# Kernel tuning notes

Hardware: AMD Instinct MI355X
Metric: run time of the kernel (lower is better)

The kernel has to match this reference:

```python
"""One inference step (prompt group + sample group) of a 1-layer hybrid decoder trunk.

Layer (sandwich RMSNorm around both sub-layers):
  xn = RMSNorm_pre(x); h = xn @ w_in  (single combined input projection, columns split into
       [q_attn | k_attn | v_attn | q_ret | k_ret | v_ret | ret_gate | merge_gate_attn | merge_gate_ret])
  branch A: sliding-window (128) grouped-query attention, 8 q heads / 2 kv heads, head_dim 64,
            partial rotary (theta 5e5) on the first 16 dims of each head, learned per-head sinks,
            computed in banded 128-query blocks (each block reads itself + previous block).
  branch B: multi-scale retention (RetNet), 4 heads, key dim 128, value dim 256,
            decay gamma_h = 1 - 2^(-5-h), RetNet rotary on q/k, chunkwise-recurrent form,
            per-head RMS group norm, swish output gate.
  each branch projected to D_MODEL, merged by per-channel sigmoid gates, then w_o.
  x = x + RMSNorm_post(mixer);  x = x + RMSNorm_post(ConvFFN(RMSNorm_pre(x)))
  ConvFFN: u = xn @ w_up (2*D_FF), causal depthwise conv (width 3) over positions,
           split -> gelu(a) * b -> @ w_down.

Inputs:
  x_prompt (BATCH, SEQ, D_MODEL), positions 0..SEQ-1
  x_sample (DEC_BATCH, DEC_SEQ, D_MODEL), positions PAST_LEN..PAST_LEN+DEC_SEQ-1
  cache_k, cache_v (DEPTH, DEC_BATCH, WINDOW, N_KV_A, HD_A): last WINDOW rotated keys / values,
      row r at position PAST_LEN-WINDOW+r
  state_ret (DEPTH, DEC_BATCH, N_HEADS_R, DK_R, DV_R): retention state after PAST_LEN tokens
  state_conv (DEPTH, DEC_BATCH, CONV_W-1, 2*D_FF): last two up-projected FFN rows
  weights with a leading DEPTH axis.
Output tuple:
  (y_prompt (BATCH,SEQ,D_MODEL), y_sample (DEC_BATCH,DEC_SEQ,D_MODEL),
   k_prompt (DEPTH,BATCH,WINDOW,N_KV_A,HD_A), v_prompt (same),
   ret_prompt (DEPTH,BATCH,N_HEADS_R,DK_R,DV_R), conv_prompt (DEPTH,BATCH,CONV_W-1,2*D_FF),
   k_sample (DEPTH,DEC_BATCH,WINDOW,N_KV_A,HD_A), v_sample (same),
   ret_sample (DEPTH,DEC_BATCH,N_HEADS_R,DK_R,DV_R), conv_sample (DEPTH,DEC_BATCH,CONV_W-1,2*D_FF))
"""
import jax, jax.numpy as jnp
from jax import lax
import numpy as np

D_MODEL = 1024
BATCH = 4
SEQ = 4096
DEPTH = 1
DEC_BATCH = 128
DEC_SEQ = 4
PAST_LEN = 16384

N_HEADS_A = 8
N_KV_A = 2
HD_A = 64
GROUP_A = N_HEADS_A // N_KV_A
WINDOW = 128
BLOCK = WINDOW
ROPE_THETA = 500000.0
ROPE_DIM = HD_A // 4
N_HEADS_R = 4
DK_R = 128
DV_R = 256
RET_CHUNK = 128
RET_THETA = 10000.0
D_FF = 3 * D_MODEL
CONV_W = 3
EPS = 1e-6
NEG_INF = -1e30

Q_A = N_HEADS_A * HD_A
KV_A = N_KV_A * HD_A
QK_R = N_HEADS_R * DK_R
V_R = N_HEADS_R * DV_R
D_IN = Q_A + 2 * KV_A + 2 * QK_R + 2 * V_R + 2 * D_MODEL


def split_points():
    sizes = [Q_A, KV_A, KV_A, QK_R, QK_R, V_R, V_R, D_MODEL, D_MODEL]
    return np.cumsum(sizes)[:-1].tolist()


def rms_norm(x, g):
    xf = x.astype(jnp.float32)
    xf = xf * lax.rsqrt(jnp.mean(xf * xf, axis=-1, keepdims=True) + EPS)
    return (xf * g.astype(jnp.float32)).astype(x.dtype)


def head_rms(x):
    return x * lax.rsqrt(jnp.mean(x * x, axis=-1, keepdims=True) + EPS)


def rope_partial(x, pos):
    half = ROPE_DIM // 2
    inv = 1.0 / (ROPE_THETA ** (jnp.arange(half, dtype=jnp.float32) / half))
    ang = pos.astype(jnp.float32)[:, None] * inv[None, :]
    cos = jnp.cos(ang)[:, None, :]
    sin = jnp.sin(ang)[:, None, :]
    xr = x[..., :ROPE_DIM].astype(jnp.float32)
    x1, x2 = xr[..., :half], xr[..., half:]
    rot = jnp.concatenate([x1 * cos - x2 * sin, x2 * cos + x1 * sin], axis=-1)
    return jnp.concatenate([rot.astype(x.dtype), x[..., ROPE_DIM:]], axis=-1)


def rope_ret(x, pos):
    ang = 1.0 / (RET_THETA ** jnp.linspace(0.0, 1.0, DK_R // 2, dtype=jnp.float32))
    ang = jnp.repeat(ang, 2)
    th = pos.astype(jnp.float32)[:, None] * ang[None, :]
    cos = jnp.cos(th)[:, None, :]
    sin = jnp.sin(th)[:, None, :]
    x1 = x[..., ::2]
    x2 = x[..., 1::2]
    rot = jnp.stack([-x2, x1], axis=-1).reshape(x.shape)
    return x * cos + rot * sin


def window_attn(q, k, v, qpos, kpos, sinks):
    B, Tq = q.shape[0], q.shape[1]
    qg = q.reshape(B, Tq, N_KV_A, GROUP_A, HD_A)
    s = jnp.einsum('bqkgd,bskd->bkgqs', qg, k).astype(jnp.float32) * (HD_A ** -0.5)
    valid = ((kpos[None, :] <= qpos[:, None])
             & (kpos[None, :] > qpos[:, None] - WINDOW)
             & (kpos[None, :] >= 0))
    s = jnp.where(valid, s, NEG_INF)
    sink = jnp.broadcast_to(sinks.astype(jnp.float32).reshape(N_KV_A, GROUP_A, 1, 1),
                            s.shape[:-1] + (1,))
    p = jax.nn.softmax(jnp.concatenate([s, sink], axis=-1), axis=-1)[..., :-1]
    o = jnp.einsum('bkgqs,bskd->bqkgd', p.astype(v.dtype), v)
    return o.reshape(B, Tq, N_HEADS_A * HD_A)


def banded_window_attn(q, k, v, pos, sinks):
    B, T = q.shape[0], q.shape[1]
    nb = T // BLOCK
    qb = q.reshape(B, nb, BLOCK, N_HEADS_A, HD_A)
    kb = k.reshape(B, nb, BLOCK, N_KV_A, HD_A)
    vb = v.reshape(B, nb, BLOCK, N_KV_A, HD_A)
    pad = ((0, 0), (1, 0), (0, 0), (0, 0), (0, 0))
    kband = jnp.concatenate([jnp.pad(kb, pad)[:, :-1], kb], axis=2)
    vband = jnp.concatenate([jnp.pad(vb, pad)[:, :-1], vb], axis=2)
    qpos = pos.reshape(nb, BLOCK)
    kpos = jnp.concatenate([qpos - BLOCK, qpos], axis=-1)
    o = jax.vmap(window_attn, in_axes=(1, 1, 1, 0, 0, None), out_axes=1)(
        qb, kband, vband, qpos, kpos, sinks)
    return o.reshape(B, T, N_HEADS_A * HD_A)


def ret_log_decay():
    return jnp.log1p(-jnp.exp2(-5.0 - jnp.arange(N_HEADS_R, dtype=jnp.float32)))


def retention_chunk(q, k, v, s0, log_g):
    L = q.shape[1]
    idx = jnp.arange(L, dtype=jnp.float32)
    diff = idx[:, None] - idx[None, :]
    dmask = jnp.where(diff >= 0, jnp.exp(log_g[:, None, None] * jnp.maximum(diff, 0.0)), 0.0)
    scores = jnp.einsum('bihd,bjhd->bhij', q, k) * dmask[None]
    inner = jnp.einsum('bhij,bjhe->bihe', scores, v)
    q_decay = jnp.exp(log_g[None, :] * (idx[:, None] + 1.0))
    cross = jnp.einsum('bihd,bhde->bihe', q, s0) * q_decay[None, :, :, None]
    k_decay = jnp.exp(log_g[None, :] * (L - 1.0 - idx[:, None]))
    s_new = (jnp.exp(log_g * L)[None, :, None, None] * s0
             + jnp.einsum('bjhd,bjhe->bhde', k * k_decay[None, :, :, None], v))
    return inner + cross, s_new


def retention(q, k, v, s0):
    B, T = q.shape[0], q.shape[1]
    c = RET_CHUNK if T % RET_CHUNK == 0 else T
    nc = T // c
    log_g = ret_log_decay()

    def to_chunks(a):
        return a.reshape((B, nc, c) + a.shape[2:]).swapaxes(0, 1)

    def step(s, qkv):
        o, s = retention_chunk(qkv[0], qkv[1], qkv[2], s, log_g)
        return s, o

    s_final, o = lax.scan(step, s0, (to_chunks(q), to_chunks(k), to_chunks(v)))
    o = o.swapaxes(0, 1).reshape(B, T, N_HEADS_R, DV_R)
    return o, s_final


def conv_ffn(xn, conv_ctx, w_up, conv_w, conv_b, w_down):
    T = xn.shape[1]
    u = xn @ w_up
    u_ext = jnp.concatenate([conv_ctx.astype(u.dtype), u], axis=1)
    c = conv_b
    for tap in range(CONV_W):
        c = c + u_ext[:, tap:tap + T] * conv_w[tap]
    a, b = jnp.split(c, 2, axis=-1)
    h = jax.nn.gelu(a, approximate=True) * b
    return h @ w_down, u_ext[:, -(CONV_W - 1):]


def trunk_layer(x, pos, ctx_k, ctx_v, ctx_pos, ret_s0, conv_ctx,
                w_in, sinks, w_a_proj, w_r_proj, w_o,
                g_pre_mix, g_post_mix, g_pre_ffn, g_post_ffn,
                w_up, conv_w, conv_b, w_down):
    B, T = x.shape[0], x.shape[1]
    xn = rms_norm(x, g_pre_mix)
    h = xn @ w_in
    q_a, k_a, v_a, q_r, k_r, v_r, gate_r, gm_a, gm_r = jnp.split(h, split_points(), axis=-1)
    q_a = rope_partial(q_a.reshape(B, T, N_HEADS_A, HD_A), pos)
    k_a = rope_partial(k_a.reshape(B, T, N_KV_A, HD_A), pos)
    v_a = v_a.reshape(B, T, N_KV_A, HD_A)
    if ctx_k is None:
        o_a = banded_window_attn(q_a, k_a, v_a, pos, sinks)
        new_k, new_v = k_a[:, -WINDOW:], v_a[:, -WINDOW:]
    else:
        k_all = jnp.concatenate([ctx_k.astype(k_a.dtype), k_a], axis=1)
        v_all = jnp.concatenate([ctx_v.astype(v_a.dtype), v_a], axis=1)
        kpos = jnp.concatenate([ctx_pos, pos])
        o_a = window_attn(q_a, k_all, v_all, pos, kpos, sinks)
        new_k, new_v = k_all[:, -WINDOW:], v_all[:, -WINDOW:]
    qr = rope_ret(q_r.reshape(B, T, N_HEADS_R, DK_R).astype(jnp.float32), pos)
    kr = rope_ret(k_r.reshape(B, T, N_HEADS_R, DK_R).astype(jnp.float32), pos) * (DK_R ** -0.5)
    vr = v_r.reshape(B, T, N_HEADS_R, DV_R).astype(jnp.float32)
    o_r, new_s = retention(qr, kr, vr, ret_s0.astype(jnp.float32))
    o_r = head_rms(o_r).reshape(B, T, V_R).astype(x.dtype)
    y_a = o_a @ w_a_proj
    y_r = (jax.nn.silu(gate_r) * o_r) @ w_r_proj
    mixed = (jax.nn.sigmoid(gm_a) * y_a + jax.nn.sigmoid(gm_r) * y_r) @ w_o
    x = x + rms_norm(mixed, g_post_mix)
    f, new_conv = conv_ffn(rms_norm(x, g_pre_ffn), conv_ctx, w_up, conv_w, conv_b, w_down)
    x = x + rms_norm(f, g_post_ffn)
    return x, new_k, new_v, new_s, new_conv


def setup_inputs(seed: int = 0) -> dict:
    key = jax.random.key(seed)
    ks = jax.random.split(key, 20)
    F2 = 2 * D_FF

    def nrm(k, shape, scale):
        return jax.random.normal(k, shape, jnp.float32) * scale

    return {
        'x_prompt': nrm(ks[0], (BATCH, SEQ, D_MODEL), 1.0),
        'x_sample': nrm(ks[1], (DEC_BATCH, DEC_SEQ, D_MODEL), 1.0),
        'cache_k': nrm(ks[2], (DEPTH, DEC_BATCH, WINDOW, N_KV_A, HD_A), 1.0),
        'cache_v': nrm(ks[3], (DEPTH, DEC_BATCH, WINDOW, N_KV_A, HD_A), 1.0),
        'state_ret': nrm(ks[4], (DEPTH, DEC_BATCH, N_HEADS_R, DK_R, DV_R), 0.3),
        'state_conv': nrm(ks[5], (DEPTH, DEC_BATCH, CONV_W - 1, F2), 1.0),
        'w_in': nrm(ks[6], (DEPTH, D_MODEL, D_IN), D_MODEL ** -0.5),
        'attn_sinks': nrm(ks[7], (DEPTH, N_HEADS_A), 0.5),
        'w_a_proj': nrm(ks[8], (DEPTH, Q_A, D_MODEL), Q_A ** -0.5),
        'w_r_proj': nrm(ks[9], (DEPTH, V_R, D_MODEL), V_R ** -0.5),
        'w_o': nrm(ks[10], (DEPTH, D_MODEL, D_MODEL), D_MODEL ** -0.5),
        'g_pre_mix': 1.0 + nrm(ks[11], (DEPTH, D_MODEL), 0.05),
        'g_post_mix': 1.0 + nrm(ks[12], (DEPTH, D_MODEL), 0.05),
        'g_pre_ffn': 1.0 + nrm(ks[13], (DEPTH, D_MODEL), 0.05),
        'g_post_ffn': 1.0 + nrm(ks[14], (DEPTH, D_MODEL), 0.05),
        'w_up': nrm(ks[15], (DEPTH, D_MODEL, F2), D_MODEL ** -0.5),
        'conv_w': nrm(ks[16], (DEPTH, CONV_W, F2), CONV_W ** -0.5),
        'conv_b': nrm(ks[17], (DEPTH, F2), 0.01),
        'w_down': nrm(ks[18], (DEPTH, D_FF, D_MODEL), D_FF ** -0.5),
    }


def reference(x_prompt, x_sample, cache_k, cache_v, state_ret, state_conv,
              w_in, attn_sinks, w_a_proj, w_r_proj, w_o,
              g_pre_mix, g_post_mix, g_pre_ffn, g_post_ffn,
              w_up, conv_w, conv_b, w_down):
    bp, tp = x_prompt.shape[0], x_prompt.shape[1]
    ts = x_sample.shape[1]
    pos_p = jnp.arange(tp, dtype=jnp.int32)
    pos_s = PAST_LEN + jnp.arange(ts, dtype=jnp.int32)
    ctx_pos = PAST_LEN - WINDOW + jnp.arange(WINDOW, dtype=jnp.int32)
    hp, hs = x_prompt, x_sample
    kp_l, vp_l, sp_l, cp_l = [], [], [], []
    ks_l, vs_l, ss_l, cs_l = [], [], [], []
    for l in range(DEPTH):
        w = (w_in[l], attn_sinks[l], w_a_proj[l], w_r_proj[l], w_o[l],
             g_pre_mix[l], g_post_mix[l], g_pre_ffn[l], g_post_ffn[l],
             w_up[l], conv_w[l], conv_b[l], w_down[l])
        ret0 = jnp.zeros((bp, N_HEADS_R, DK_R, DV_R), jnp.float32)
        conv0 = jnp.zeros((bp, CONV_W - 1, 2 * D_FF), x_prompt.dtype)
        hp, kp, vp, sp, cp = trunk_layer(hp, pos_p, None, None, None, ret0, conv0, *w)
        hs, kss, vss, sss, css = trunk_layer(hs, pos_s, cache_k[l], cache_v[l], ctx_pos,
                                             state_ret[l], state_conv[l], *w)
        kp_l.append(kp); vp_l.append(vp); sp_l.append(sp); cp_l.append(cp)
        ks_l.append(kss); vs_l.append(vss); ss_l.append(sss); cs_l.append(css)
    k_prompt = jnp.stack(kp_l)
    v_prompt = jnp.stack(vp_l)
    ret_prompt = jnp.stack(sp_l)
    conv_prompt = jnp.stack(cp_l)
    k_sample = jnp.stack(ks_l)
    v_sample = jnp.stack(vs_l)
    ret_sample = jnp.stack(ss_l)
    conv_sample = jnp.stack(cs_l)
    return (hp, hs, k_prompt, v_prompt, ret_prompt, conv_prompt,
            k_sample, v_sample, ret_sample, conv_sample)
```

## Files before the change

kernel.hip:

```cpp
#include <hip/hip_runtime.h>
#include <hip/hip_cooperative_groups.h>
#include <cstdio>
#include <cstdint>
#include <cmath>
namespace cg = cooperative_groups;
namespace pg8 {
#define PG8_LAS __attribute__((address_space(3)))
typedef unsigned short bf16_t;
typedef short bf16x8 __attribute__((ext_vector_type(8)));
typedef float f32x4 __attribute__((ext_vector_type(4)));
typedef unsigned u32x4 __attribute__((ext_vector_type(4)));
constexpr int BM = 256, BK = 64, HALF = 128, HTB = HALF * BK * 2  , STAGE_BYTES = 8 * HTB, NXCD = 8, WGM = 8;

__host__ __device__ __forceinline__ int lds_byte(int r, int c) { const int st = (r >> 4) * 2 + (c >> 5), rr = r & 15, cc = c & 31, ob = rr * 64 + cc * 2; return st * 1024 + (ob ^ (((ob >> 9) & 1) << 5)); }
__host__ __device__ __forceinline__ void stage_rc(int b, int& R, int& C) { const int st = b / 1024, sb = b % 1024, swz = sb ^ (((sb >> 9) & 1) << 5); R = (st >> 1) * 16 + swz / 64; C = (st & 1) * 32 + (swz % 64) / 2; }
__host__ __device__ __forceinline__ int perm32(int rho) { const int n = rho >> 4, i = rho & 15; return 8 * (i >> 2) + 4 * n + (i & 3); }

struct Unit { int pm, pn; };
struct Gemm { const bf16_t* A; const bf16_t* Bt; int M, N, K, lda; };

struct StaticOrder {
    int nM, nN, nwg, G, c;
    __host__ __device__ void init(int M, int N, int G_, int c_) { nM = M / BM; nN = N / BM; nwg = nM * nN; G = G_; c = c_; }
    __host__ __device__ bool next(int i, Unit& u) const {
        const long L = (long)i * G + c; if (L >= nwg) return false;
        int wgid = (int)L; { const int q = nwg / NXCD, r = nwg % NXCD, xcd = wgid % NXCD, off = wgid / NXCD; wgid = (xcd < r ? xcd * (q + 1) : r * (q + 1) + (xcd - r) * q) + off; }
        const int nig = WGM * nN, gid = wgid / nig, fm = gid * WGM, gsz = (nM - fm) < WGM ? (nM - fm) : WGM;
        u.pm = fm + ((wgid % nig) % gsz); u.pn = (wgid % nig) / gsz; return true;
    }
    __device__ __forceinline__ void a_ready(const Unit&) const {}
    __device__ __forceinline__ void done(const Unit&) const {}
};

__device__ __forceinline__ unsigned cvt_pk_bf16(float lo, float hi) { unsigned r; asm volatile("v_cvt_pk_bf16_f32 %0, %1, %2" : "=v"(r) : "v"(lo), "v"(hi)); return r; }
typedef float f32x2 __attribute__((ext_vector_type(2)));
__device__ __forceinline__ f32x2 gelu_pk(f32x2 v) {
    const f32x2 av = __builtin_elementwise_abs(v), d = av * 0.2316418882f + 1.0f;
    f32x2 t; t.x = __builtin_amdgcn_rcpf(d.x); t.y = __builtin_amdgcn_rcpf(d.y);
    f32x2 q = t * 0.5307027145f + (-0.7265760135f); q = q * t + 0.7107068705f; q = q * t + (-0.142248368f); q = q * t + 0.127414796f; q = q * t;
    const f32x2 s = (v * v) * (-0.72134752044f);
    f32x2 e; e.x = __builtin_amdgcn_exp2f(s.x); e.y = __builtin_amdgcn_exp2f(s.y);
    const f32x2 m = v * (q * e), r = v - m;
    f32x2 o; o.x = v.x < 0.f ? m.x : r.x; o.y = v.y < 0.f ? m.y : r.y; return o;
}

template <int ACT  > struct EpiBf16 {
    static constexpr bool PERM = true, AFTER_DRAIN = false; static_assert(ACT == 0 || ACT == 1, "EpiBf16: ACT is 0 (none) or 1 (gelu_pk)");
    bf16_t* O; int ldc; const float* bias; int split_cols; size_t split_stride; float scale0;
    __device__ __forceinline__ void operator()(const f32x4 (&acc)[2][2][4][2], const Unit& u, int wr, int wc, int fr, int fq) const {
        const int row0 = u.pm * BM + wr * 64 + fr; int colt = u.pn * BM; bf16_t* base = O;
        float sc = 1.f; if (split_cols) { const int t = colt / split_cols; base += (size_t)t * split_stride; colt -= t * split_cols; if (t == 0) sc = scale0; }
        const int col0 = colt + wc * 32 + 8 * fq, bcol0 = u.pn * BM + wc * 32 + 8 * fq;
        f32x4 bv[2][2];
#pragma unroll
        for (int bj = 0; bj < 2; ++bj)
#pragma unroll
            for (int n = 0; n < 2; ++n) bv[bj][n] = bias ? *(const f32x4*)(bias + bcol0 + bj * HALF + 4 * n) : (f32x4){0.f, 0.f, 0.f, 0.f};
#pragma unroll
        for (int ai = 0; ai < 2; ++ai)
#pragma unroll
            for (int m = 0; m < 4; ++m) { bf16_t* rowp = base + (size_t)(row0 + ai * HALF + m * 16) * ldc + col0;
#pragma unroll
                for (int bj = 0; bj < 2; ++bj) { f32x4 v0 = acc[ai][bj][m][0] + bv[bj][0], v1 = acc[ai][bj][m][1] + bv[bj][1];
                    if (ACT == 1) { f32x2 a = gelu_pk((f32x2){v0[0], v0[1]}), b = gelu_pk((f32x2){v0[2], v0[3]}), c = gelu_pk((f32x2){v1[0], v1[1]}), d = gelu_pk((f32x2){v1[2], v1[3]});
                        v0 = (f32x4){a.x, a.y, b.x, b.y}; v1 = (f32x4){c.x, c.y, d.x, d.y}; }
                    v0 = v0 * sc; v1 = v1 * sc; u32x4 w; w.x = cvt_pk_bf16(v0[0], v0[1]); w.y = cvt_pk_bf16(v0[2], v0[3]); w.z = cvt_pk_bf16(v1[0], v1[1]); w.w = cvt_pk_bf16(v1[2], v1[3]);
                    *(u32x4*)(rowp + bj * HALF) = w; } }
    }
};

typedef float f32x2e __attribute__((ext_vector_type(2)));
typedef unsigned u32x2e __attribute__((ext_vector_type(2)));
__device__ __forceinline__ float bf_lo(unsigned w) { return __uint_as_float(w << 16); }
__device__ __forceinline__ float bf_hi(unsigned w) { return __uint_as_float(w & 0xffff0000u); }
__device__ __forceinline__ float sigmoidf_(float x) { return __builtin_amdgcn_rcpf(1.0f + __expf(-x)); }
constexpr int E_MP = 16384, E_DIN = 5888;

struct EpiH {
    static constexpr bool PERM = true, AFTER_DRAIN = false;
    bf16_t* H; const f32x2e* tabA; const f32x2e* tabR;
    __device__ __forceinline__ void operator()(const f32x4 (&acc)[2][2][4][2], const Unit& u, int wr, int wc, int fr, int fq) const {
        const int pn = u.pn;
        const int row0 = u.pm * BM + wr * 64 + fr;
        const int colt = pn * BM + wc * 32 + 8 * fq;
#pragma unroll
        for (int ai = 0; ai < 2; ++ai)
#pragma unroll
            for (int m = 0; m < 4; ++m) {
                const int row = row0 + ai * HALF + m * 16;
                const int tp = row < E_MP ? (row & 4095) : 4096 + (row & 3);
#pragma unroll
                for (int bj = 0; bj < 2; ++bj) {
                    float v[8];
#pragma unroll
                    for (int j = 0; j < 4; ++j) { v[j] = acc[ai][bj][m][0][j]; v[4 + j] = acc[ai][bj][m][1][j]; }
                    int mode = 0; float sc = 1.f;
                    if (pn < 2) { mode = 1; sc = 0.125f; }
                    else if (pn == 2) { mode = (bj == 0) ? 1 : 0; }
                    else if (pn < 5) { mode = 2; }
                    else if (pn < 7) { mode = 2; sc = 0.08838834764831845f; }
                    if (mode == 1) {
                        const bool rot = ((wc & 1) == 0) && (fq < 2);
                        const float sgn = (fq == 0) ? -1.f : 1.f;
#pragma unroll
                        for (int j = 0; j < 8; ++j) {
                            const float partner = __shfl_xor(v[j], 16);
                            const f32x2e cs = tabA[tp * 8 + j];
                            const float o = v[j] * cs.x + sgn * partner * cs.y;
                            v[j] = (rot ? o : v[j]) * sc;
                        }
                    } else if (mode == 2) {
                        const int pi = ((bj * HALF + wc * 32 + 8 * fq) & 127) >> 1;
#pragma unroll
                        for (int p = 0; p < 4; ++p) {
                            const f32x2e cs = tabR[tp * 64 + pi + p];
                            const float x0 = v[2 * p], x1 = v[2 * p + 1];
                            v[2 * p] = (x0 * cs.x - x1 * cs.y) * sc; v[2 * p + 1] = (x1 * cs.x + x0 * cs.y) * sc;
                        }
                    }
                    u32x4 w; w.x = cvt_pk_bf16(v[0], v[1]); w.y = cvt_pk_bf16(v[2], v[3]); w.z = cvt_pk_bf16(v[4], v[5]); w.w = cvt_pk_bf16(v[6], v[7]);
                    *(u32x4*)(H + (size_t)row * E_DIN + colt + bj * HALF) = w;
                }
            }
    }
};

template <bool ADD> struct EpiGate {
    static constexpr bool PERM = true, AFTER_DRAIN = false;
    bf16_t* T; const bf16_t* gate; int ldg;
    __device__ __forceinline__ void operator()(const f32x4 (&acc)[2][2][4][2], const Unit& u, int wr, int wc, int fr, int fq) const {
        const int row0 = u.pm * BM + wr * 64 + fr, col0 = u.pn * BM + wc * 32 + 8 * fq;
#pragma unroll
        for (int ai = 0; ai < 2; ++ai)
#pragma unroll
            for (int m = 0; m < 4; ++m) {
                const int row = row0 + ai * HALF + m * 16;
#pragma unroll
                for (int bj = 0; bj < 2; ++bj) {
                    const u32x4 gw = *(const u32x4*)(gate + (size_t)row * ldg + col0 + bj * HALF);
                    bf16_t* tp = T + (size_t)row * 1024 + col0 + bj * HALF;
                    u32x4 old = (u32x4){0u, 0u, 0u, 0u}; if (ADD) old = *(const u32x4*)tp;
                    float o[8];
#pragma unroll
                    for (int j = 0; j < 4; ++j) {
                        const unsigned g2 = gw[j], o2 = old[j];
                        const float a0 = acc[ai][bj][m][j >> 1][(j & 1) * 2], a1 = acc[ai][bj][m][j >> 1][(j & 1) * 2 + 1];
                        o[2 * j] = bf_lo(o2) + sigmoidf_(bf_lo(g2)) * a0; o[2 * j + 1] = bf_hi(o2) + sigmoidf_(bf_hi(g2)) * a1;
                    }
                    u32x4 w; w.x = cvt_pk_bf16(o[0], o[1]); w.y = cvt_pk_bf16(o[2], o[3]); w.z = cvt_pk_bf16(o[4], o[5]); w.w = cvt_pk_bf16(o[6], o[7]);
                    *(u32x4*)tp = w;
                }
            }
    }
};

struct EpiF32 {
    static constexpr bool PERM = true, AFTER_DRAIN = false;
    float* O;
    __device__ __forceinline__ void operator()(const f32x4 (&acc)[2][2][4][2], const Unit& u, int wr, int wc, int fr, int fq) const {
        const int row0 = u.pm * BM + wr * 64 + fr, col0 = u.pn * BM + wc * 32 + 8 * fq;
#pragma unroll
        for (int ai = 0; ai < 2; ++ai)
#pragma unroll
            for (int m = 0; m < 4; ++m) {
                float* rp = O + (size_t)(row0 + ai * HALF + m * 16) * 1024 + col0;
#pragma unroll
                for (int bj = 0; bj < 2; ++bj) { *(f32x4*)(rp + bj * HALF) = acc[ai][bj][m][0]; *(f32x4*)(rp + bj * HALF + 4) = acc[ai][bj][m][1]; }
            }
    }
};

__device__ __forceinline__ float dpp_ror1(float x) { return __builtin_bit_cast(float, __builtin_amdgcn_update_dpp(0, __builtin_bit_cast(int, x), 0x121, 0xf, 0xf, false)); }
__device__ __forceinline__ float dpp_ror2(float x) { return __builtin_bit_cast(float, __builtin_amdgcn_update_dpp(0, __builtin_bit_cast(int, x), 0x122, 0xf, 0xf, false)); }
__device__ __forceinline__ float gelu_tanh(float x) { const float u2 = 1.5957691216057308f * (x + 0.044715f * x * x * x); return x * __builtin_amdgcn_rcpf(1.0f + __expf(-u2)); }
struct EpiUp {
    static constexpr bool PERM = true, AFTER_DRAIN = false;
    bf16_t* G; bf16_t* UH; bf16_t* US; float* conv_prompt; float* conv_sample; const float* conv_w; const float* conv_b;
    __device__ __forceinline__ void operator()(const f32x4 (&acc)[2][2][4][2], const Unit& u, int wr, int wc, int fr, int fq) const {
        const int row0 = u.pm * BM + wr * 64 + fr;
        const bool sample = u.pm >= 64;
        u32x2e keep[2][4];
#pragma unroll
        for (int n = 0; n < 2; ++n) {
            const int ch = u.pn * HALF + wc * 32 + 8 * fq + 4 * n;
            const f32x4 wa0 = *(const f32x4*)(conv_w + ch), wa1 = *(const f32x4*)(conv_w + 6144 + ch), wa2 = *(const f32x4*)(conv_w + 12288 + ch), ba = *(const f32x4*)(conv_b + ch);
            const f32x4 wb0 = *(const f32x4*)(conv_w + 3072 + ch), wb1 = *(const f32x4*)(conv_w + 6144 + 3072 + ch), wb2 = *(const f32x4*)(conv_w + 12288 + 3072 + ch), bb = *(const f32x4*)(conv_b + 3072 + ch);
#pragma unroll
            for (int ai = 0; ai < 2; ++ai)
#pragma unroll
                for (int m = 0; m < 4; ++m) {
                    const int row = row0 + ai * HALF + m * 16;
                    const f32x4 ua = acc[ai][0][m][n], ub = acc[ai][1][m][n];
                    const f32x4 pa = acc[ai][0][m > 0 ? m - 1 : 0][n], pb = acc[ai][1][m > 0 ? m - 1 : 0][n];
                    float g[4];
#pragma unroll
                    for (int rp = 0; rp < 2; ++rp) {
                        f32x2e a0v, a1v, a2v, b0v, b1v, b2v;
#pragma unroll
                        for (int e = 0; e < 2; ++e) { const int r = 2 * rp + e;
                            a0v[e] = ua[r]; b0v[e] = ub[r];
                            a1v[e] = dpp_ror1(fr == 15 ? pa[r] : ua[r]); a2v[e] = dpp_ror2(fr >= 14 ? pa[r] : ua[r]);
                            b1v[e] = dpp_ror1(fr == 15 ? pb[r] : ub[r]); b2v[e] = dpp_ror2(fr >= 14 ? pb[r] : ub[r]); }
                        const f32x2e wa0v = {wa0[2 * rp], wa0[2 * rp + 1]}, wa1v = {wa1[2 * rp], wa1[2 * rp + 1]}, wa2v = {wa2[2 * rp], wa2[2 * rp + 1]}, bav = {ba[2 * rp], ba[2 * rp + 1]};
                        const f32x2e wb0v = {wb0[2 * rp], wb0[2 * rp + 1]}, wb1v = {wb1[2 * rp], wb1[2 * rp + 1]}, wb2v = {wb2[2 * rp], wb2[2 * rp + 1]}, bbv = {bb[2 * rp], bb[2 * rp + 1]};
                        const f32x2e ca = bav + wa0v * a2v + wa1v * a1v + wa2v * a0v;
                        const f32x2e cb = bbv + wb0v * b2v + wb1v * b1v + wb2v * b0v;
                        const f32x2e u2 = ca * (ca * ca * (-0.044715f * 1.5957691216057308f * 1.4426950408889634f) + (-1.5957691216057308f * 1.4426950408889634f));
                        f32x2e den; den.x = __builtin_amdgcn_rcpf(1.0f + __builtin_amdgcn_exp2f(u2.x)); den.y = __builtin_amdgcn_rcpf(1.0f + __builtin_amdgcn_exp2f(u2.y));
                        const f32x2e gv = ca * den * cb;
                        g[2 * rp] = gv.x; g[2 * rp + 1] = gv.y;
                    }
                    if (!sample) {
                        { u32x2e w; w.x = cvt_pk_bf16(g[0], g[1]); w.y = cvt_pk_bf16(g[2], g[3]);
                          if (n == 0) keep[ai][m] = w;
                          else if (!(m == 0 && fr < 2)) { u32x4 w4; w4.x = keep[ai][m].x; w4.y = keep[ai][m].y; w4.z = w.x; w4.w = w.y; *(u32x4*)(G + (size_t)row * 3072 + ch - 4) = w4; } }
                        if ((m == 0 && fr < 2) || (m == 3 && fr >= 14)) {
                            const int hrow = (row >> 6) * 4 + ((row + 2) & 63);
                            u32x2e w; w.x = cvt_pk_bf16(ua[0], ua[1]); w.y = cvt_pk_bf16(ua[2], ua[3]); *(u32x2e*)(UH + (size_t)hrow * 6144 + ch) = w;
                            w.x = cvt_pk_bf16(ub[0], ub[1]); w.y = cvt_pk_bf16(ub[2], ub[3]); *(u32x2e*)(UH + (size_t)hrow * 6144 + 3072 + ch) = w;
                        }
                        if ((row & 4095) >= 4094) {
                            float* cp = conv_prompt + ((size_t)(row >> 12) * 2 + ((row & 4095) - 4094)) * 6144;
                            *(f32x4*)(cp + ch) = ua; *(f32x4*)(cp + 3072 + ch) = ub;
                        }
                    } else {
                        const int sr = row - E_MP;
                        u32x2e w; w.x = cvt_pk_bf16(ua[0], ua[1]); w.y = cvt_pk_bf16(ua[2], ua[3]); *(u32x2e*)(US + (size_t)sr * 6144 + ch) = w;
                        w.x = cvt_pk_bf16(ub[0], ub[1]); w.y = cvt_pk_bf16(ub[2], ub[3]); *(u32x2e*)(US + (size_t)sr * 6144 + 3072 + ch) = w;
                        if ((sr & 3) >= 2) {
                            float* cp = conv_sample + ((size_t)(sr >> 2) * 2 + ((sr & 3) - 2)) * 6144;
                            *(f32x4*)(cp + ch) = ua; *(f32x4*)(cp + 3072 + ch) = ub;
                        }
                    }
                }
        }
    }
};

template <class Epi, class Sched, bool ALIGN_EPI = false, bool SP2 = false>
__device__ __forceinline__ void gemm_phase(PG8_LAS unsigned char* lds, const Gemm g, const Sched& S, const Epi& E) {
    const int tid = threadIdx.x, wid = __builtin_amdgcn_readfirstlane(tid >> 6), lane = tid & 63, wr = wid >> 2, wc = wid & 3, fr = lane & 15, fq = lane >> 4;
    const int K = g.K, nt = K / BK, lda = g.lda;
    unsigned voffA[2], voffB[2];
#pragma unroll
    for (int i = 0; i < 2; ++i) { int R, C; stage_rc(tid * 16 + i * 8192, R, C); const int Rb = Epi::PERM ? ((R & ~31) + perm32(R & 31)) : R;
        voffA[i] = (unsigned)(R * lda + C) * 2u; voffB[i] = (unsigned)(Rb * K + C) * 2u; }
    const size_t kstep = (size_t)(BK * 2);
    const size_t hstepA = (size_t)HALF * lda * 2, hstepB = (size_t)HALF * K * 2;
    const size_t tstepA = 2 * hstepA, tstepB = 2 * hstepB;
    const unsigned ldsw = (unsigned)wid * 1024u;
    const int aoff = lds_byte(wr * 64 + fr, fq * 8), boff = lds_byte(wc * 32 + fr, fq * 8);
#define PG8_SA(b, h) (((b) * 2 + (h)) * HTB)
#define PG8_SB(b, h) ((4 + (b) * 2 + (h)) * HTB)
#define PG8_STAGE(bufoff, gbase, voff) do { _Pragma("unroll") for (int _i = 0; _i < 2; ++_i) \
        __builtin_amdgcn_global_load_lds((const unsigned*)((const char*)(gbase) + (voff)[_i]), (PG8_LAS unsigned*)(lds + (bufoff) + ldsw + _i * 8192), 16, 0, 0); } while (0)
#define PG8_LDA(dst, b, h) do { _Pragma("unroll") for (int m = 0; m < 4; ++m) _Pragma("unroll") for (int k = 0; k < 2; ++k) dst[m][k] = *(const PG8_LAS bf16x8*)(lds + PG8_SA(b, h) + aoff + m * 2048 + k * 1024); } while (0)
#define PG8_LDB(dst, b, h) do { _Pragma("unroll") for (int n = 0; n < 2; ++n) _Pragma("unroll") for (int k = 0; k < 2; ++k) dst[n][k] = *(const PG8_LAS bf16x8*)(lds + PG8_SB(b, h) + boff + n * 2048 + k * 1024); } while (0)
#define PG8_MMA(ai, bj, At, Bt) do { __builtin_amdgcn_s_setprio(1); _Pragma("unroll") for (int m = 0; m < 4; ++m) _Pragma("unroll") for (int n = 0; n < 2; ++n) _Pragma("unroll") for (int k = 0; k < 2; ++k) \
        acc[ai][bj][m][n] = __builtin_amdgcn_mfma_f32_16x16x32_bf16(Bt[n][k], At[m][k], acc[ai][bj][m][n], 0, 0, 0); __builtin_amdgcn_s_setprio(0); } while (0)
#define PG8_WAIT_V(n) asm volatile("s_waitcnt vmcnt(" #n ")" ::: "memory")
#define PG8_WAIT_L(n) asm volatile("s_waitcnt lgkmcnt(" #n ")" ::: "memory")
#define PG8_BAR __builtin_amdgcn_s_barrier()
#define PG8_SCHED __builtin_amdgcn_sched_barrier(0)
    Unit cur, nxt; int ui = 0;
    if (!S.next(0, cur)) return;
    f32x4 acc[2][2][4][2];
#pragma unroll
    for (int a = 0; a < 2; ++a)
#pragma unroll
        for (int b = 0; b < 2; ++b)
#pragma unroll
            for (int m = 0; m < 4; ++m)
#pragma unroll
                for (int n = 0; n < 2; ++n) acc[a][b][m][n] = (f32x4){0.f, 0.f, 0.f, 0.f};
    bf16x8 At[4][2], B0[2][2], B1[2][2];
    const char* cA = (const char*)g.A + (size_t)cur.pm * tstepA; const char* cB = (const char*)g.Bt + (size_t)cur.pn * tstepB;
    S.a_ready(cur);
    if constexpr (SP2) {
        PG8_STAGE(PG8_SB(0, 0), cB, voffB); PG8_STAGE(PG8_SB(0, 1), cB + hstepB, voffB); PG8_STAGE(PG8_SA(0, 0), cA, voffA); PG8_STAGE(PG8_SA(0, 1), cA + hstepA, voffA);
        if (wr == 1) PG8_BAR;
        PG8_WAIT_V(2); PG8_BAR;
        PG8_STAGE(PG8_SB(1, 0), cB + kstep, voffB); PG8_STAGE(PG8_SA(1, 0), cA + kstep, voffA); PG8_STAGE(PG8_SB(1, 1), cB + hstepB + kstep, voffB);
        PG8_WAIT_V(6); PG8_BAR;
    } else {
        PG8_STAGE(PG8_SB(0, 0), cB, voffB); PG8_STAGE(PG8_SA(0, 0), cA, voffA); PG8_STAGE(PG8_SB(0, 1), cB + hstepB, voffB); PG8_STAGE(PG8_SA(0, 1), cA + hstepA, voffA);
        if (wr == 1) PG8_BAR;
        PG8_WAIT_V(4); PG8_BAR;
        PG8_STAGE(PG8_SB(1, 0), cB + kstep, voffB); PG8_STAGE(PG8_SA(1, 0), cA + kstep, voffA); PG8_STAGE(PG8_SB(1, 1), cB + hstepB + kstep, voffB);
        PG8_WAIT_V(6); PG8_BAR;
    }
    for (;;) {
        const bool has_next = S.next(ui + 1, nxt);
        const char* nA = has_next ? (const char*)g.A + (size_t)nxt.pm * tstepA : cA; const char* nB = has_next ? (const char*)g.Bt + (size_t)nxt.pn * tstepB : cB;
        for (int t = 0; t < nt; t += 2) {
            const bool last = (t == nt - 2);
            const char* a1 = cA + (size_t)(t + 1) * kstep;
            const char* a2 = last ? nA : cA + (size_t)(t + 2) * kstep; const char* b2 = last ? nB : cB + (size_t)(t + 2) * kstep;
            const char* a3 = a2 + kstep; const char* b3 = b2 + kstep;
            if (last && has_next) S.a_ready(nxt);
            if constexpr (SP2) {
            PG8_LDB(B0, 0, 0); PG8_LDB(B1, 0, 1); PG8_SCHED; PG8_LDA(At, 0, 0); PG8_STAGE(PG8_SA(1, 1), a1 + hstepA, voffA);
            PG8_WAIT_V(8); PG8_WAIT_L(0); PG8_BAR; PG8_MMA(0, 0, At, B0); PG8_MMA(0, 1, At, B1); PG8_BAR; PG8_SCHED;
            PG8_LDA(At, 0, 1); PG8_STAGE(PG8_SB(0, 0), b2, voffB); PG8_STAGE(PG8_SB(0, 1), b2 + hstepB, voffB); PG8_STAGE(PG8_SA(0, 0), a2, voffA);
            PG8_WAIT_V(8); PG8_WAIT_L(0); PG8_BAR; PG8_MMA(1, 0, At, B0); PG8_MMA(1, 1, At, B1); PG8_BAR; PG8_SCHED;
            PG8_LDB(B0, 1, 0); PG8_LDB(B1, 1, 1); PG8_SCHED; PG8_LDA(At, 1, 0); PG8_STAGE(PG8_SA(0, 1), a2 + hstepA, voffA);
            PG8_WAIT_V(8); PG8_WAIT_L(0); PG8_BAR; PG8_MMA(0, 0, At, B0); PG8_MMA(0, 1, At, B1); PG8_BAR; PG8_SCHED;
            PG8_LDA(At, 1, 1); PG8_STAGE(PG8_SB(1, 0), b3, voffB); PG8_STAGE(PG8_SB(1, 1), b3 + hstepB, voffB); PG8_STAGE(PG8_SA(1, 0), a3, voffA);
            PG8_WAIT_V(8); PG8_WAIT_L(0); PG8_BAR; PG8_MMA(1, 0, At, B0); PG8_MMA(1, 1, At, B1); PG8_BAR; PG8_SCHED;
            } else {
            PG8_LDB(B0, 0, 0); PG8_SCHED; PG8_LDA(At, 0, 0); PG8_STAGE(PG8_SA(1, 1), a1 + hstepA, voffA);
            PG8_WAIT_L(8); PG8_BAR; PG8_WAIT_L(0); PG8_MMA(0, 0, At, B0); PG8_BAR; PG8_SCHED;
            PG8_LDB(B1, 0, 1); PG8_STAGE(PG8_SB(0, 0), b2, voffB);
            PG8_BAR; PG8_WAIT_L(0); PG8_MMA(0, 1, At, B1); PG8_BAR;
            PG8_LDA(At, 0, 1); PG8_STAGE(PG8_SA(0, 0), a2, voffA);
            PG8_BAR; PG8_WAIT_L(0); PG8_MMA(1, 0, At, B0); PG8_BAR; PG8_SCHED;
            PG8_STAGE(PG8_SB(0, 1), b2 + hstepB, voffB);
            PG8_WAIT_V(6); PG8_BAR; PG8_MMA(1, 1, At, B1); PG8_BAR;
            PG8_LDB(B0, 1, 0); PG8_SCHED; PG8_LDA(At, 1, 0); PG8_STAGE(PG8_SA(0, 1), a2 + hstepA, voffA);
            PG8_WAIT_L(8); PG8_BAR; PG8_WAIT_L(0); PG8_MMA(0, 0, At, B0); PG8_BAR; PG8_SCHED;
            PG8_LDB(B1, 1, 1); PG8_STAGE(PG8_SB(1, 0), b3, voffB);
            PG8_BAR; PG8_WAIT_L(0); PG8_MMA(0, 1, At, B1); PG8_BAR;
            PG8_LDA(At, 1, 1); PG8_STAGE(PG8_SA(1, 0), a3, voffA);
            PG8_BAR; PG8_WAIT_L(0); PG8_MMA(1, 0, At, B0); PG8_BAR; PG8_SCHED;
            PG8_STAGE(PG8_SB(1, 1), b3 + hstepB, voffB);
            PG8_WAIT_V(6); PG8_BAR; PG8_MMA(1, 1, At, B1); PG8_BAR;
            }
        }
        if constexpr (ALIGN_EPI) { if (wr == 0) PG8_BAR; }
        if constexpr (!Epi::AFTER_DRAIN) { E(acc, cur, wr, wc, fr, fq); S.done(cur); }
        if (!has_next) break;
#pragma unroll
        for (int a = 0; a < 2; ++a)
#pragma unroll
            for (int b = 0; b < 2; ++b)
#pragma unroll
                for (int m = 0; m < 4; ++m)
#pragma unroll
                    for (int n = 0; n < 2; ++n) acc[a][b][m][n] = (f32x4){0.f, 0.f, 0.f, 0.f};
        cur = nxt; cA = nA; cB = nB; ++ui;
        if constexpr (ALIGN_EPI) { if (wr == 1) PG8_BAR; }
    }
    PG8_WAIT_V(0);
    if constexpr (!ALIGN_EPI) { if (wr == 0) PG8_BAR; }
    PG8_BAR;
    if constexpr (Epi::AFTER_DRAIN) { E.fused(acc, cur, wr, wc, fr, fq, lds, wid, lane); S.done(cur); }
#undef PG8_SA
#undef PG8_SB
#undef PG8_STAGE
#undef PG8_LDA
#undef PG8_LDB
#undef PG8_MMA
#undef PG8_WAIT_V
#undef PG8_WAIT_L
#undef PG8_BAR
#undef PG8_SCHED
}
}

#define LAS __attribute__((address_space(3)))
using pg8::bf16_t; using pg8::bf16x8; using pg8::f32x4; using pg8::u32x4;
typedef float f32x2 __attribute__((ext_vector_type(2)));
typedef unsigned u32x2 __attribute__((ext_vector_type(2)));
typedef short v4i16 __attribute__((ext_vector_type(4)));

constexpr int MP = 16384, MS = 512, M = MP + MS, D = 1024, DIN = 5888, F2 = 6144, DFF = 3072, TSEQ = 4096;
constexpr int C_QA = 0, C_KA = 512, C_VA = 640, C_QR = 768, C_KR = 1280, C_VR = 1792, C_GATE = 2816, C_GMA = 3840, C_GMR = 4864;
constexpr float EPS = 1e-6f;
constexpr int NTHREADS = 512, NWAVES = 8;
constexpr int LDS_BYTES = 147456;

constexpr size_t MiB = 1u << 20;
constexpr size_t WS_BAR = 41 * 65536;
constexpr size_t WS_TABA = 0, WS_TABR = 512 * 1024;
constexpr size_t WS_WIN = 3 * MiB;
constexpr size_t WS_WUP = WS_WIN + (size_t)DIN * D * 2;
constexpr size_t WS_WDN = WS_WUP + (size_t)F2 * D * 2;
constexpr size_t WS_XN = WS_WDN + (size_t)D * DFF * 2;
constexpr size_t WS_R1 = WS_XN + (size_t)M * D * 2;
constexpr size_t R1_G = 0, R1_F = (size_t)M * DFF * 2, R1_UH = R1_F + (size_t)M * D * 2, R1_US = R1_UH + (size_t)264 * 4 * F2 * 2, R1_X1 = R1_US + (size_t)MS * F2 * 2, R1_END = R1_X1 + (size_t)M * D * 2;
static_assert(R1_END <= (size_t)M * DIN * 2, "R1 overlay");
static_assert(WS_R1 + (size_t)M * DIN * 2 <= 256 * MiB, "ws map");
constexpr size_t O_Y = 0, O_KP = (size_t)M * D, O_VP = O_KP + 65536, O_RP = O_VP + 65536, O_CP = O_RP + 524288, O_KS = O_CP + 49152, O_VS = O_KS + 2097152, O_RS = O_VS + 2097152, O_CS = O_RS + 16777216, O_END = O_CS + 1572864;

struct Args {
    const float *x_prompt, *x_sample, *cache_k, *cache_v, *state_ret, *state_conv, *w_in, *sinks, *w_a, *w_r, *w_o, *g_pre_mix, *g_post_mix, *g_pre_ffn, *g_post_ffn, *w_up, *conv_w, *conv_b, *w_down;
    float* out; unsigned char* ws; int ph_lo, ph_hi;
};

__device__ __forceinline__ float bf2f(bf16_t h) { return __uint_as_float((unsigned)h << 16); }
__device__ __forceinline__ float bflo(unsigned w) { return __uint_as_float(w << 16); }
__device__ __forceinline__ float bfhi(unsigned w) { return __uint_as_float(w & 0xffff0000u); }
__device__ __forceinline__ unsigned pk2(float lo, float hi) { return pg8::cvt_pk_bf16(lo, hi); }
__device__ __forceinline__ float wave_sum(float v) {
#pragma unroll
    for (int o = 1; o < 64; o <<= 1) v += __shfl_xor(v, o);
    return v;
}
__device__ __forceinline__ float wave_max(float v) {
#pragma unroll
    for (int o = 1; o < 64; o <<= 1) v = fmaxf(v, __shfl_xor(v, o));
    return v;
}
__device__ __forceinline__ float ret_log2g(int h) { return log2f(1.0f - exp2f(-5.0f - (float)h)); }
__device__ __forceinline__ bf16x8 tr_pair(const LAS unsigned char* p0, const LAS unsigned char* p1) {
    const v4i16 a = __builtin_amdgcn_ds_read_tr16_b64_v4i16((LAS v4i16*)p0), b = __builtin_amdgcn_ds_read_tr16_b64_v4i16((LAS v4i16*)p1);
    return (bf16x8){a[0], a[1], a[2], a[3], b[0], b[1], b[2], b[3]};
}
__device__ __forceinline__ bf16x8 cat8(u32x2 a, u32x2 b) { const u32x4 w = {a.x, a.y, b.x, b.y}; return __builtin_bit_cast(bf16x8, w); }

__device__ __forceinline__ void p0_transpose_item(const float* W, int K, int N, bf16_t* WT, int k0, int n0, int drow0, LAS float* scr, int lane) {
    f32x4 wv[8];
#pragma unroll
    for (int i = 0; i < 8; ++i) wv[i] = *(const f32x4*)(W + (size_t)(k0 + 8 * i + (lane >> 3)) * N + n0 + 4 * (lane & 7));
#pragma unroll
    for (int i = 0; i < 8; ++i) { LAS float* d = scr + (8 * i + (lane >> 3)) * 33 + 4 * (lane & 7); d[0] = wv[i].x; d[1] = wv[i].y; d[2] = wv[i].z; d[3] = wv[i].w; }
    asm volatile("s_waitcnt lgkmcnt(0)" ::: "memory");
    const int c = lane & 7;
#pragma unroll
    for (int j = 0; j < 4; ++j) { const int n = (lane >> 3) + 8 * j; const LAS float* s = scr + (8 * c) * 33 + n;
        u32x4 o; o.x = pk2(s[0 * 33], s[1 * 33]); o.y = pk2(s[2 * 33], s[3 * 33]); o.z = pk2(s[4 * 33], s[5 * 33]); o.w = pk2(s[6 * 33], s[7 * 33]);
        *(u32x4*)(WT + (size_t)(drow0 + n) * K + k0 + 8 * c) = o; }
    asm volatile("s_waitcnt lgkmcnt(0)" ::: "memory");
}
__device__ __forceinline__ void rms_row_to_bf16(const float* xrow, const float* g, bf16_t* orow, int lane) {
    f32x4 v[4]; float s = 0.f;
#pragma unroll
    for (int j = 0; j < 4; ++j) { v[j] = *((const f32x4*)xrow + lane + 64 * j); s += (v[j].x * v[j].x + v[j].y * v[j].y) + (v[j].z * v[j].z + v[j].w * v[j].w); }
    const float rstd = rsqrtf(wave_sum(s) * (1.f / D) + EPS);
#pragma unroll
    for (int j = 0; j < 4; ++j) { const f32x4 gg = *((const f32x4*)g + lane + 64 * j);
        u32x2 w; w.x = pk2(v[j].x * rstd * gg.x, v[j].y * rstd * gg.y); w.y = pk2(v[j].z * rstd * gg.z, v[j].w * rstd * gg.w);
        *((u32x2*)orow + lane + 64 * j) = w; }
}
__device__ __forceinline__ void p0_prologue(const Args& a, LAS unsigned char* lds, int tid, int lane, int wave) {
    unsigned char* ws = a.ws;
    LAS float* scr = (LAS float*)(lds + wave * 16384);
    const int gw = blockIdx.x * NWAVES + wave, NGW = gridDim.x * NWAVES;
    bf16_t* WinT = (bf16_t*)(ws + WS_WIN); bf16_t* WupT = (bf16_t*)(ws + WS_WUP); bf16_t* WdnT = (bf16_t*)(ws + WS_WDN);
    bf16_t* WoT = (bf16_t*)(a.out + O_CS); bf16_t* WaT = WoT + 1024 * 1024; bf16_t* WrT = WaT + 1024 * 512;
    constexpr int I_IN = 16 * (DIN / 32), I_A = 8 * 32, I_R = 16 * 32, I_O = 16 * 32, I_UP = 16 * (F2 / 32), I_DN = 48 * 32;
    constexpr int NITEMS = I_IN + I_A + I_R + I_O + I_UP + I_DN;
    for (int it = gw; it < NITEMS; it += NGW) {
        int r = it;
        if (r < I_IN) { const int nb = r % (DIN / 32), kb = r / (DIN / 32); p0_transpose_item(a.w_in, D, DIN, WinT, 64 * kb, 32 * nb, 32 * nb, scr, lane); continue; } r -= I_IN;
        if (r < I_A) { const int nb = r % 32, kb = r / 32; p0_transpose_item(a.w_a, 512, D, WaT, 64 * kb, 32 * nb, 32 * nb, scr, lane); continue; } r -= I_A;
        if (r < I_R) { const int nb = r % 32, kb = r / 32; p0_transpose_item(a.w_r, D, D, WrT, 64 * kb, 32 * nb, 32 * nb, scr, lane); continue; } r -= I_R;
        if (r < I_O) { const int nb = r % 32, kb = r / 32; p0_transpose_item(a.w_o, D, D, WoT, 64 * kb, 32 * nb, 32 * nb, scr, lane); continue; } r -= I_O;
        if (r < I_UP) { const int nb = r % (F2 / 32), kb = r / (F2 / 32); const int n0 = 32 * nb;
            const int drow = n0 < DFF ? (n0 / 128) * 256 + (n0 % 128) : ((n0 - DFF) / 128) * 256 + 128 + ((n0 - DFF) % 128);
            p0_transpose_item(a.w_up, D, F2, WupT, 64 * kb, n0, drow, scr, lane); continue; } r -= I_UP;
        { const int nb = r % 32, kb = r / 32; p0_transpose_item(a.w_down, DFF, D, WdnT, 64 * kb, 32 * nb, 32 * nb, scr, lane); }
    }
    bf16_t* XN = (bf16_t*)(ws + WS_XN);
    for (int m = gw; m < M; m += NGW) { const float* xr = m < MP ? a.x_prompt + (size_t)m * D : a.x_sample + (size_t)(m - MP) * D; rms_row_to_bf16(xr, a.g_pre_mix, XN + (size_t)m * D, lane); }
    f32x2* tabA = (f32x2*)(ws + WS_TABA); f32x2* tabR = (f32x2*)(ws + WS_TABR);
    __syncthreads();
    LAS float* invs = (LAS float*)lds;
    if (tid < 72) invs[tid] = tid < 8 ? (float)(1.0 / pow(500000.0, (double)((float)tid / 8.0f))) : (float)(1.0 / pow(10000.0, (double)((float)(tid - 8) / 63.0f)));
    __syncthreads();
    const int gt = blockIdx.x * NTHREADS + tid, NGT = gridDim.x * NTHREADS;
    for (int e = gt; e < 4100 * 72; e += NGT) {
        const int tp = e / 72, i = e % 72; const int pos = tp < 4096 ? tp : 16384 + (tp - 4096);
        const float ang = (float)pos * invs[i];
        const double rev = (double)ang * 0.15915494309189535; const float fr = (float)(rev - rint(rev));
        const f32x2 cs = {__builtin_amdgcn_cosf(fr), __builtin_amdgcn_sinf(fr)};
        if (i < 8) tabA[tp * 8 + i] = cs; else tabR[tp * 64 + (i - 8)] = cs;
    }
}

__device__ __forceinline__ void attn_prompt_unit(bf16_t* H, const float* sinks, LAS unsigned char* lds, int b, int qb, int head, int tid, int lane, int wave) {
    const int g = head >> 2, fr = lane & 15, fq = lane >> 4;
    const size_t rowbase = (size_t)b * TSEQ + (size_t)qb * 128;
    LAS unsigned char* Kimg = lds; LAS unsigned char* Vimg = lds + 36864;
#pragma unroll
    for (int i = 0; i < 4; ++i) {
        const int id = tid + NTHREADS * i, kidx = id >> 3, ch = id & 7;
        u32x4 kv = {0u, 0u, 0u, 0u}, vv = {0u, 0u, 0u, 0u};
        if (qb > 0 || kidx >= 128) { const bf16_t* src = H + (rowbase - 128 + kidx) * DIN; kv = *(const u32x4*)(src + C_KA + g * 64 + ch * 8); vv = *(const u32x4*)(src + C_VA + g * 64 + ch * 8); }
        *(LAS u32x4*)(Kimg + kidx * 144 + ch * 16) = kv; *(LAS u32x4*)(Vimg + kidx * 144 + ch * 16) = vv;
    }
    const size_t qrow = rowbase + 16 * wave + fr;
    bf16x8 qf[2];
#pragma unroll
    for (int ks = 0; ks < 2; ++ks) qf[ks] = *(const bf16x8*)(H + qrow * DIN + C_QA + head * 64 + 32 * ks + 8 * fq);
    __syncthreads();
    f32x4 s[10];
#pragma unroll
    for (int nn = 0; nn < 9; ++nn) {
        s[nn] = (f32x4){0.f, 0.f, 0.f, 0.f};
        const int krow = 16 * (wave + nn) + fr;
#pragma unroll
        for (int ks = 0; ks < 2; ++ks) { const bf16x8 kf = *(const LAS bf16x8*)(Kimg + krow * 144 + (32 * ks + 8 * fq) * 2); s[nn] = __builtin_amdgcn_mfma_f32_16x16x32_bf16(kf, qf[ks], s[nn], 0, 0, 0); }
    }
    s[9] = (f32x4){0.f, 0.f, 0.f, 0.f};
    const int qi = 16 * wave + fr; const float sink = sinks[head];
    float mx = sink;
#pragma unroll
    for (int nn = 0; nn < 9; ++nn)
#pragma unroll
        for (int r = 0; r < 4; ++r) { const int kidx = 16 * (wave + nn) + 4 * fq + r; const bool valid = (kidx > qi) && (kidx <= qi + 128) && (qb > 0 || kidx >= 128);
            s[nn][r] = valid ? s[nn][r] : -1e30f; mx = fmaxf(mx, s[nn][r]); }
    mx = fmaxf(mx, __shfl_xor(mx, 16)); mx = fmaxf(mx, __shfl_xor(mx, 32));
    float sum = 0.f;
#pragma unroll
    for (int nn = 0; nn < 9; ++nn)
#pragma unroll
        for (int r = 0; r < 4; ++r) { const float p = s[nn][r] > -1e29f ? __expf(s[nn][r] - mx) : 0.f; s[nn][r] = p; sum += p; }
    sum += __shfl_xor(sum, 16); sum += __shfl_xor(sum, 32);
    sum += __expf(sink - mx);
    f32x4 o[4];
#pragma unroll
    for (int db = 0; db < 4; ++db) o[db] = (f32x4){0.f, 0.f, 0.f, 0.f};
    const int tq = (lane & 15) >> 2, tpp = lane & 3;
#pragma unroll
    for (int G = 0; G < 5; ++G) {
        const u32x4 pw = {pk2(s[2 * G][0], s[2 * G][1]), pk2(s[2 * G][2], s[2 * G][3]), pk2(s[2 * G + 1][0], s[2 * G + 1][1]), pk2(s[2 * G + 1][2], s[2 * G + 1][3])};
        const bf16x8 pf = __builtin_bit_cast(bf16x8, pw);
        int k0 = 16 * (wave + 2 * G) + 4 * fq + tq, k1 = k0 + 16; k0 = k0 > 255 ? 255 : k0; k1 = k1 > 255 ? 255 : k1;
#pragma unroll
        for (int db = 0; db < 4; ++db) {
            const int colb = (32 * (db >> 1) + 8 * tpp + 4 * (db & 1)) * 2; const bf16x8 vf = tr_pair(Vimg + k0 * 144 + colb, Vimg + k1 * 144 + colb);
            o[db] = __builtin_amdgcn_mfma_f32_16x16x32_bf16(vf, pf, o[db], 0, 0, 0);
        }
    }
    const float inv = 1.0f / sum;
#pragma unroll
    for (int dp = 0; dp < 2; ++dp) { u32x4 w; w.x = pk2(o[2 * dp][0] * inv, o[2 * dp][1] * inv); w.y = pk2(o[2 * dp][2] * inv, o[2 * dp][3] * inv); w.z = pk2(o[2 * dp + 1][0] * inv, o[2 * dp + 1][1] * inv); w.w = pk2(o[2 * dp + 1][2] * inv, o[2 * dp + 1][3] * inv);
        *(u32x4*)(H + qrow * DIN + C_QA + head * 64 + 32 * dp + 8 * fq) = w; }
    __syncthreads();
}

__device__ __forceinline__ void attn_sample_unit(const Args& a, bf16_t* H, LAS unsigned char* lds, int b, int tid, int lane, int wave) {
    const int head = wave, g = head >> 2; const size_t r0 = (size_t)MP + 4 * b;
    LAS float* qs = (LAS float*)(lds + wave * 4096); LAS float* ps = qs + 256;
#pragma unroll
    for (int t = 0; t < 4; ++t) qs[t * 64 + lane] = bf2f(H[(r0 + t) * DIN + C_QA + head * 64 + lane]);
    asm volatile("s_waitcnt lgkmcnt(0)" ::: "memory");
    float sc[3][4];
    {
        const float* kp0 = a.cache_k + ((size_t)(b * 128 + lane) * 2 + g) * 64; const float* kp1 = kp0 + (size_t)64 * 128;
        const bf16_t* kpn = H + (r0 + (lane & 3)) * DIN + C_KA + g * 64;
#pragma unroll
        for (int t = 0; t < 4; ++t) { sc[0][t] = 0.f; sc[1][t] = 0.f; sc[2][t] = 0.f; }
#pragma nounroll
        for (int hf = 0; hf < 2; ++hf) {
            f32x4 kv0[8], kv1[8]; u32x4 kw[4];
#pragma unroll
            for (int d4 = 0; d4 < 8; ++d4) { kv0[d4] = *(const f32x4*)(kp0 + 32 * hf + 4 * d4); kv1[d4] = *(const f32x4*)(kp1 + 32 * hf + 4 * d4); }
#pragma unroll
            for (int c8 = 0; c8 < 4; ++c8) kw[c8] = *(const u32x4*)(kpn + 32 * hf + 8 * c8);
#pragma unroll
            for (int d4 = 0; d4 < 8; ++d4)
#pragma unroll
                for (int e = 0; e < 4; ++e) { const int d = 4 * d4 + e; const unsigned w = kw[d >> 3][(d & 7) >> 1]; const float kn = (d & 1) ? bfhi(w) : bflo(w);
#pragma unroll
                    for (int t = 0; t < 4; ++t) { const float q = qs[t * 64 + 32 * hf + d]; sc[0][t] += q * kv0[d4][e]; sc[1][t] += q * kv1[d4][e]; sc[2][t] += q * kn; } }
        }
    }
    const float sink = a.sinks[head];
    float inv[4];
#pragma unroll
    for (int t = 0; t < 4; ++t) {
        const bool v0 = lane > t, v1 = true, v2 = (lane < 4) && (lane <= t);
        const float s0 = v0 ? sc[0][t] : -1e30f, s1 = v1 ? sc[1][t] : -1e30f, s2 = v2 ? sc[2][t] : -1e30f;
        const float mx = fmaxf(wave_max(fmaxf(fmaxf(s0, s1), s2)), sink);
        const float p0 = v0 ? __expf(s0 - mx) : 0.f, p1 = __expf(s1 - mx), p2 = v2 ? __expf(s2 - mx) : 0.f;
        const float sum = wave_sum(p0 + p1 + p2) + __expf(sink - mx);
        inv[t] = 1.0f / sum;
        ps[t * 136 + lane] = p0; ps[t * 136 + 64 + lane] = p1; if (lane < 4) ps[t * 136 + 128 + lane] = p2;
    }
    asm volatile("s_waitcnt lgkmcnt(0)" ::: "memory");
    float o0 = 0.f, o1 = 0.f, o2 = 0.f, o3 = 0.f;
    const float* vp = a.cache_v + ((size_t)(b * 128) * 2 + g) * 64 + lane;
#pragma nounroll
    for (int rb = 0; rb < 2; ++rb) {
        float vx[64];
#pragma unroll
        for (int r = 0; r < 64; ++r) vx[r] = vp[(size_t)(64 * rb + r) * 128];
#pragma unroll
        for (int r = 0; r < 64; ++r) { const int rr = 64 * rb + r; o0 += ps[0 * 136 + rr] * vx[r]; o1 += ps[1 * 136 + rr] * vx[r]; o2 += ps[2 * 136 + rr] * vx[r]; o3 += ps[3 * 136 + rr] * vx[r]; }
    }
#pragma unroll
    for (int tn = 0; tn < 4; ++tn) { const float vx = bf2f(H[(r0 + tn) * DIN + C_VA + g * 64 + lane]); o0 += ps[0 * 136 + 128 + tn] * vx; o1 += ps[1 * 136 + 128 + tn] * vx; o2 += ps[2 * 136 + 128 + tn] * vx; o3 += ps[3 * 136 + 128 + tn] * vx; }
    H[(r0 + 0) * DIN + C_QA + head * 64 + lane] = (bf16_t)(pk2(o0 * inv[0], 0.f) & 0xffffu);
    H[(r0 + 1) * DIN + C_QA + head * 64 + lane] = (bf16_t)(pk2(o1 * inv[1], 0.f) & 0xffffu);
    H[(r0 + 2) * DIN + C_QA + head * 64 + lane] = (bf16_t)(pk2(o2 * inv[2], 0.f) & 0xffffu);
    H[(r0 + 3) * DIN + C_QA + head * 64 + lane] = (bf16_t)(pk2(o3 * inv[3], 0.f) & 0xffffu);
    float* ko = a.out + O_KS + (size_t)b * 128 * 128; float* vo = a.out + O_VS + (size_t)b * 128 * 128;
    const float* ki = a.cache_k + (size_t)b * 128 * 128 + 4 * 128; const float* vi = a.cache_v + (size_t)b * 128 * 128 + 4 * 128;
    for (int i = tid; i < 124 * 32; i += NTHREADS) { ((f32x4*)ko)[i] = ((const f32x4*)ki)[i]; ((f32x4*)vo)[i] = ((const f32x4*)vi)[i]; }
    { const int t = tid >> 7, gd = tid & 127;
      ko[(size_t)(124 + t) * 128 + gd] = bf2f(H[(r0 + t) * DIN + C_KA + gd]); vo[(size_t)(124 + t) * 128 + gd] = bf2f(H[(r0 + t) * DIN + C_VA + gd]); }
}

__device__ __forceinline__ void ret_u_unit(const bf16_t* H, bf16_t* ST, LAS unsigned char* lds, int b, int c, int h, int tid, int lane, int wave) {
    const size_t rowc = (size_t)b * TSEQ + (size_t)c * 128; const float l2g = ret_log2g(h);
    LAS unsigned char* Kimg = lds; LAS unsigned char* Vimg = lds + 36864;
#pragma unroll
    for (int i = 0; i < 4; ++i) { const int id = tid + NTHREADS * i, j = id >> 4, ch = id & 15;
        const u32x4 kv = *(const u32x4*)(H + (rowc + j) * DIN + C_KR + h * 128 + ch * 8); const float kd = exp2f(l2g * (float)(127 - j));
        u32x4 w; w.x = pk2(bflo(kv.x) * kd, bfhi(kv.x) * kd); w.y = pk2(bflo(kv.y) * kd, bfhi(kv.y) * kd); w.z = pk2(bflo(kv.z) * kd, bfhi(kv.z) * kd); w.w = pk2(bflo(kv.w) * kd, bfhi(kv.w) * kd);
        *(LAS u32x4*)(Kimg + j * 288 + ch * 16) = w; }
#pragma unroll
    for (int i = 0; i < 8; ++i) { const int id = tid + NTHREADS * i, j = id >> 5, ch = id & 31;
        *(LAS u32x4*)(Vimg + j * 544 + ch * 16) = *(const u32x4*)(H + (rowc + j) * DIN + C_VR + h * 256 + ch * 8); }
    __syncthreads();
    const int fr = lane & 15, fq = lane >> 4, tq = fr >> 2, tpp = lane & 3;
    f32x4 acc[2][8];
#pragma unroll
    for (int i = 0; i < 2; ++i)
#pragma unroll
        for (int j = 0; j < 8; ++j) acc[i][j] = (f32x4){0.f, 0.f, 0.f, 0.f};
#pragma unroll
    for (int ks = 0; ks < 4; ++ks) {
        const int j0 = 32 * ks + 4 * fq + tq, j1 = j0 + 16;
        bf16x8 vf[2];
#pragma unroll
        for (int i = 0; i < 2; ++i) { const int col = 32 * wave + 8 * tpp + 4 * i; vf[i] = tr_pair(Vimg + j0 * 544 + col * 2, Vimg + j1 * 544 + col * 2); }
#pragma unroll
        for (int kb = 0; kb < 8; ++kb) { const int col = 16 * kb + 4 * tpp; const bf16x8 kf = tr_pair(Kimg + j0 * 288 + col * 2, Kimg + j1 * 288 + col * 2);
#pragma unroll
            for (int i = 0; i < 2; ++i) acc[i][kb] = __builtin_amdgcn_mfma_f32_16x16x32_bf16(vf[i], kf, acc[i][kb], 0, 0, 0); }
    }
    bf16_t* U = ST + ((size_t)(b * 32 + c) * 4 + h) * 32768;
#pragma unroll
    for (int kb = 0; kb < 8; ++kb) { u32x4 w; w.x = pk2(acc[0][kb][0], acc[0][kb][1]); w.y = pk2(acc[0][kb][2], acc[0][kb][3]); w.z = pk2(acc[1][kb][0], acc[1][kb][1]); w.w = pk2(acc[1][kb][2], acc[1][kb][3]);
        *(u32x4*)(U + (size_t)(16 * kb + fr) * 256 + 32 * wave + 8 * fq) = w; }
    __syncthreads();
}

__device__ __forceinline__ void ret_sample_unit(const Args& a, bf16_t* H, LAS unsigned char* lds, int b, int h, int tid, int lane, int wave) {
    const size_t r0 = (size_t)MP + 4 * b; const float g = 1.0f - exp2f(-5.0f - (float)h);
    LAS float* qs = (LAS float*)lds; LAS float* ks = qs + 512; LAS float* po = ks + 512; LAS float* red = po + 2048;
    const int dv = tid & 255, half = tid >> 8;
    for (int i = tid; i < 1024; i += NTHREADS) { const int which = i >> 9, t = (i >> 7) & 3, d = i & 127;
        const float v = bf2f(H[(r0 + t) * DIN + (which ? C_KR : C_QR) + h * 128 + d]); if (which) ks[t * 128 + d] = v; else qs[t * 128 + d] = v; }
    float vt[4], gt[4];
#pragma unroll
    for (int t = 0; t < 4; ++t) { vt[t] = bf2f(H[(r0 + t) * DIN + C_VR + h * 256 + dv]); gt[t] = bf2f(H[(r0 + t) * DIN + C_GATE + h * 256 + dv]); }
    float S[64];
    const float* sp = a.state_ret + ((size_t)(b * 4 + h) * 128 + 64 * half) * 256 + dv;
#pragma unroll
    for (int d = 0; d < 64; ++d) S[d] = sp[(size_t)d * 256];
    __syncthreads();
#pragma unroll
    for (int t = 0; t < 4; ++t) { float o = 0.f;
#pragma unroll
        for (int d = 0; d < 64; ++d) { S[d] = g * S[d] + ks[t * 128 + 64 * half + d] * vt[t]; o += qs[t * 128 + 64 * half + d] * S[d]; }
        po[(half * 4 + t) * 256 + dv] = o; }
    float* so = a.out + O_RS + ((size_t)(b * 4 + h) * 128 + 64 * half) * 256 + dv;
#pragma unroll
    for (int d = 0; d < 64; ++d) so[(size_t)d * 256] = S[d];
    __syncthreads();
    float ot[4];
#pragma unroll
    for (int t = 0; t < 4; ++t) { ot[t] = po[t * 256 + dv] + po[(4 + t) * 256 + dv]; const float sq = wave_sum(half == 0 ? ot[t] * ot[t] : 0.f); if (lane == 0) red[wave * 4 + t] = sq; }
    __syncthreads();
    if (half == 0) {
#pragma unroll
        for (int t = 0; t < 4; ++t) { float ss = 0.f;
#pragma unroll
            for (int w = 0; w < 8; ++w) ss += red[w * 4 + t];
            const float rstd = rsqrtf(ss * (1.f / 256.f) + EPS); const float gv = gt[t]; const float sil = gv / (1.0f + __expf(-gv));
            H[(r0 + t) * DIN + C_VR + h * 256 + dv] = (bf16_t)(pk2(ot[t] * rstd * sil, 0.f) & 0xffffu); }
    }
    __syncthreads();
}

__device__ __forceinline__ void ret_out_unit(bf16_t* H, const bf16_t* ST, LAS unsigned char* lds, int b, int c, int h, int tid, int lane, int wave) {
    const size_t rowc = (size_t)b * TSEQ + (size_t)c * 128; const float l2g = ret_log2g(h);
    LAS unsigned char* Kimg = lds; LAS unsigned char* BIG = lds + 36864;
    const int fr = lane & 15, fq = lane >> 4, tq = fr >> 2, tpp = lane & 3;
    const int qi = 16 * wave + fr; const size_t qrow = rowc + qi;
    u32x4 kreg[4], sreg[8], vreg[8]; u32x4 greg[8];
#pragma unroll
    for (int i = 0; i < 4; ++i) { const int id = tid + NTHREADS * i, j = id >> 4, ch = id & 15; kreg[i] = *(const u32x4*)(H + (rowc + j) * DIN + C_KR + h * 128 + ch * 8); }
    if (c > 0) {
        const bf16_t* S = ST + ((size_t)(b * 32 + c) * 4 + h) * 32768;
#pragma unroll
        for (int i = 0; i < 8; ++i) { const int id = tid + NTHREADS * i, dk = id >> 5, ch = id & 31; sreg[i] = *(const u32x4*)(S + (size_t)dk * 256 + ch * 8); }
    }
    bf16x8 qf[4];
#pragma unroll
    for (int ks = 0; ks < 4; ++ks) { const bf16_t* qp = H + qrow * DIN + C_QR + h * 128 + 32 * ks + 4 * fq; qf[ks] = cat8(*(const u32x2*)qp, *(const u32x2*)(qp + 16)); }
#pragma unroll
    for (int i = 0; i < 8; ++i) { const int id = tid + NTHREADS * i, j = id >> 5, ch = id & 31; vreg[i] = *(const u32x4*)(H + (rowc + j) * DIN + C_VR + h * 256 + ch * 8); }
#pragma unroll
    for (int i = 0; i < 4; ++i) { const int id = tid + NTHREADS * i, j = id >> 4, ch = id & 15; *(LAS u32x4*)(Kimg + j * 288 + ch * 16) = kreg[i]; }
    if (c > 0) {
#pragma unroll
        for (int i = 0; i < 8; ++i) { const int id = tid + NTHREADS * i, dk = id >> 5, ch = id & 31; *(LAS u32x4*)(BIG + dk * 544 + ch * 16) = sreg[i]; }
    }
    __syncthreads();
    f32x4 acc[16];
#pragma unroll
    for (int k = 0; k < 16; ++k) acc[k] = (f32x4){0.f, 0.f, 0.f, 0.f};
    if (c > 0) {
#pragma unroll
        for (int ks = 0; ks < 4; ++ks) { const int d0 = 32 * ks + 4 * fq + tq, d1 = d0 + 16;
#pragma unroll
            for (int blk = 0; blk < 16; ++blk) { const int colb = (32 * (blk >> 1) + 8 * tpp + 4 * (blk & 1)) * 2; const bf16x8 sf = tr_pair(BIG + d0 * 544 + colb, BIG + d1 * 544 + colb);
                acc[blk] = __builtin_amdgcn_mfma_f32_16x16x32_bf16(sf, qf[ks], acc[blk], 0, 0, 0); } }
        const float qd = exp2f(l2g * (float)(qi + 1));
#pragma unroll
        for (int blk = 0; blk < 16; ++blk) acc[blk] = acc[blk] * qd;
    }
    bf16x8 pf[4];
#pragma unroll
    for (int G = 0; G < 4; ++G) {
        f32x4 sc[2];
#pragma unroll
        for (int e = 0; e < 2; ++e) { const int jb = 2 * G + e; sc[e] = (f32x4){0.f, 0.f, 0.f, 0.f};
            if (jb <= wave) {
#pragma unroll
                for (int ks = 0; ks < 4; ++ks) { const LAS unsigned char* kp = Kimg + (16 * jb + fr) * 288 + (32 * ks + 4 * fq) * 2;
                    const bf16x8 kf = cat8(*(const LAS u32x2*)kp, *(const LAS u32x2*)(kp + 32)); sc[e] = __builtin_amdgcn_mfma_f32_16x16x32_bf16(kf, qf[ks], sc[e], 0, 0, 0); }
#pragma unroll
                for (int r = 0; r < 4; ++r) { const int j = 16 * jb + 4 * fq + r; sc[e][r] = (j <= qi) ? sc[e][r] * exp2f(l2g * (float)(qi - j)) : 0.f; }
            } }
        const u32x4 pw = {pk2(sc[0][0], sc[0][1]), pk2(sc[0][2], sc[0][3]), pk2(sc[1][0], sc[1][1]), pk2(sc[1][2], sc[1][3])};
        pf[G] = __builtin_bit_cast(bf16x8, pw);
    }
    __syncthreads();
#pragma unroll
    for (int i = 0; i < 8; ++i) { const int id = tid + NTHREADS * i, j = id >> 5, ch = id & 31; *(LAS u32x4*)(BIG + j * 544 + ch * 16) = vreg[i]; }
#pragma unroll
    for (int k = 0; k < 8; ++k) greg[k] = *(const u32x4*)(H + qrow * DIN + C_GATE + h * 256 + 32 * k + 8 * fq);
    __syncthreads();
#pragma unroll
    for (int G = 0; G < 4; ++G) {
        if (2 * G <= wave) { const int j0 = 32 * G + 4 * fq + tq, j1 = j0 + 16;
#pragma unroll
            for (int blk = 0; blk < 16; ++blk) { const int colb = (32 * (blk >> 1) + 8 * tpp + 4 * (blk & 1)) * 2; const bf16x8 vf = tr_pair(BIG + j0 * 544 + colb, BIG + j1 * 544 + colb);
                acc[blk] = __builtin_amdgcn_mfma_f32_16x16x32_bf16(vf, pf[G], acc[blk], 0, 0, 0); } }
    }
    float ss = 0.f;
#pragma unroll
    for (int blk = 0; blk < 16; ++blk) ss += (acc[blk][0] * acc[blk][0] + acc[blk][1] * acc[blk][1]) + (acc[blk][2] * acc[blk][2] + acc[blk][3] * acc[blk][3]);
    ss += __shfl_xor(ss, 16); ss += __shfl_xor(ss, 32);
    const float rstd = rsqrtf(ss * (1.f / 256.f) + EPS);
#pragma unroll
    for (int k = 0; k < 8; ++k) {
        const u32x4 gw = greg[k]; u32x4 w;
#pragma unroll
        for (int q = 0; q < 4; ++q) { const float g0 = bflo(gw[q]), g1 = bfhi(gw[q]); const f32x4 av = acc[2 * k + (q >> 1)];
            const float a0 = av[(2 * q) & 3], a1 = av[(2 * q + 1) & 3];
            w[q] = pk2(a0 * rstd * g0 / (1.f + __expf(-g0)), a1 * rstd * g1 / (1.f + __expf(-g1))); }
        *(u32x4*)(H + qrow * DIN + C_VR + h * 256 + 32 * k + 8 * fq) = w;
    }
    __syncthreads();
}

__device__ __forceinline__ f32x4 tail_gemm(const bf16_t* A, int lda, const bf16_t* Bt, int K, LAS unsigned char* lds, int tid, int lane, int wave, f32x4 acc) {
    const int fr = lane & 15, fq = lane >> 4, nc = K / 512;
    LAS unsigned char* Ai = lds; LAS unsigned char* Bi = lds + 33280;
    u32x4 ra[4], rb[8];
#pragma unroll
    for (int i = 0; i < 4; ++i) { const int id = tid + NTHREADS * i; ra[i] = *(const u32x4*)(A + (size_t)(id >> 6) * lda + (id & 63) * 8); }
#pragma unroll
    for (int i = 0; i < 8; ++i) { const int id = tid + NTHREADS * i; rb[i] = *(const u32x4*)(Bt + (size_t)(id >> 6) * K + (id & 63) * 8); }
#pragma nounroll
    for (int c = 0; c < nc; ++c) {
#pragma unroll
        for (int i = 0; i < 4; ++i) { const int id = tid + NTHREADS * i; *(LAS u32x4*)(Ai + (id >> 6) * 1040 + (id & 63) * 16) = ra[i]; }
#pragma unroll
        for (int i = 0; i < 8; ++i) { const int id = tid + NTHREADS * i; *(LAS u32x4*)(Bi + (id >> 6) * 1040 + (id & 63) * 16) = rb[i]; }
        __syncthreads();
        if (c + 1 < nc) {
#pragma unroll
            for (int i = 0; i < 4; ++i) { const int id = tid + NTHREADS * i; ra[i] = *(const u32x4*)(A + (size_t)(id >> 6) * lda + (c + 1) * 512 + (id & 63) * 8); }
#pragma unroll
            for (int i = 0; i < 8; ++i) { const int id = tid + NTHREADS * i; rb[i] = *(const u32x4*)(Bt + (size_t)(id >> 6) * K + (c + 1) * 512 + (id & 63) * 8); }
        }
        const LAS unsigned char* ap = Ai + (16 * (wave >> 2) + fr) * 1040 + fq * 16; const LAS unsigned char* bp = Bi + (16 * (wave & 3) + fr) * 1040 + fq * 16;
#pragma unroll
        for (int ks = 0; ks < 16; ++ks) { const bf16x8 av = *(const LAS bf16x8*)(ap + ks * 64), bv = *(const LAS bf16x8*)(bp + ks * 64); acc = __builtin_amdgcn_mfma_f32_16x16x32_bf16(bv, av, acc, 0, 0, 0); }
        __syncthreads();
    }
    return acc;
}

#define XB_TMO      128
#define XB_XCNT(j)  (256  + 64 * (j))
#define XB_XSUB(j)  (1280 + 64 * (j))
#define XB_XGEN(j)  (2304 + 64 * (j))
#define XB_TOP      3328
#define XB_TOPGEN   3392
#define XCD_BAR_WORDS 3456
#define XB_SPIN_CAP (1u << 18)

__device__ __forceinline__ unsigned xb_ld(unsigned* p)              { return __hip_atomic_load(p, __ATOMIC_RELAXED, __HIP_MEMORY_SCOPE_AGENT); }
__device__ __forceinline__ unsigned xb_add(unsigned* p, unsigned v) { return __hip_atomic_fetch_add(p, v, __ATOMIC_RELAXED, __HIP_MEMORY_SCOPE_AGENT); }
__device__ __forceinline__ unsigned xb_xcc_id() { return (unsigned)__builtin_amdgcn_s_getreg((3 << 11) | 20) & 0xFu; }
#define XB_SPIN(cond, bar) do { unsigned _sp = 0; while (cond) { __builtin_amdgcn_s_sleep(1); \
    if ((++_sp & 255u) == 0u) { if (xb_ld(&(bar)[XB_TMO])) break; if (_sp > XB_SPIN_CAP) { atomicAdd(&(bar)[XB_TMO], 1u); break; } } } } while (0)

struct XcdBarrier {
    unsigned* bar; unsigned x;
    volatile LAS unsigned* st;
};

__device__ __forceinline__ XcdBarrier xcd_barrier_post(unsigned* bar, volatile LAS unsigned* st) {
    XcdBarrier b; b.bar = bar; b.x = xb_xcc_id(); b.st = st;
    if (threadIdx.x == 0) (void)xb_add(&bar[XB_XCNT(b.x)], 1u);
    return b;
}
__device__ __forceinline__ void xcd_barrier_complete(unsigned* bar, unsigned x, unsigned& nloc, unsigned& nx) {
    const unsigned G = gridDim.x * gridDim.y * gridDim.z;
    unsigned sum, cnt, mine, sp = 0u;
    for (;;) {
        sum = 0u; cnt = 0u; mine = 0u;
#pragma unroll
        for (unsigned j = 0; j < 16; ++j) { const unsigned c = xb_ld(&bar[XB_XCNT(j)]); sum += c; cnt += (c > 0u) ? 1u : 0u; mine = (j == x) ? c : mine; }
        if (sum == G) break;
        __builtin_amdgcn_s_sleep(1);
        if ((++sp & 255u) == 0u) { if (xb_ld(&bar[XB_TMO])) break; if (sp > XB_SPIN_CAP) { atomicAdd(&bar[XB_TMO], 1u); break; } }
    }
    nloc = mine > 0u ? mine : 1u; nx = cnt > 0u ? cnt : 1u;
}

__device__ __forceinline__ void xcd_barrier(const XcdBarrier& b) {
    asm volatile("s_waitcnt vmcnt(0)" ::: "memory");
    __syncthreads();
    if (threadIdx.x == 0) {
        unsigned* bar = b.bar;
        __builtin_amdgcn_s_waitcnt(0);
        unsigned nloc = b.st[0], nx = b.st[1];
        if (nloc == 0u) { xcd_barrier_complete(bar, b.x, nloc, nx); b.st[0] = nloc; b.st[1] = nx; }
        const unsigned old = xb_add(&bar[XB_XSUB(b.x)], 1u);
        const unsigned gen = old / nloc;
        if (old + 1u == (gen + 1u) * nloc) {
            __builtin_amdgcn_fence(__ATOMIC_RELEASE, "agent");
            asm volatile("s_waitcnt vmcnt(0)" ::: "memory");
            const unsigned og = xb_add(&bar[XB_TOP], 1u);
            const unsigned tg = og / nx;
            if (og + 1u == (tg + 1u) * nx) xb_add(&bar[XB_TOPGEN], 1u);
            else XB_SPIN(xb_ld(&bar[XB_TOPGEN]) == tg, bar);
            __builtin_amdgcn_fence(__ATOMIC_ACQUIRE, "agent");
            xb_add(&bar[XB_XGEN(b.x)], 1u);
            asm volatile("s_waitcnt vmcnt(0)" ::: "memory");
        } else {
            XB_SPIN(xb_ld(&bar[XB_XGEN(b.x)]) == gen, bar);
            __builtin_amdgcn_fence(__ATOMIC_ACQUIRE, "agent");
            asm volatile("s_waitcnt vmcnt(0)" ::: "memory");
        }
    }
    __syncthreads();
}


__global__ void __launch_bounds__(NTHREADS, 2) fwd_megakernel(Args a) {
    extern __shared__ __attribute__((aligned(16))) unsigned char lds_raw[];
    LAS unsigned char* lds = (LAS unsigned char*)lds_raw;
    cg::grid_group grid = cg::this_grid();
    const int tid = threadIdx.x, lane = tid & 63, wave = __builtin_amdgcn_readfirstlane(tid >> 6);
    const int nblk = gridDim.x, blk = blockIdx.x;
    unsigned char* ws = a.ws;
    bf16_t* WinT = (bf16_t*)(ws + WS_WIN); bf16_t* WupT = (bf16_t*)(ws + WS_WUP); bf16_t* WdnT = (bf16_t*)(ws + WS_WDN);
    bf16_t* WoT = (bf16_t*)(a.out + O_CS); bf16_t* WaT = WoT + 1024 * 1024; bf16_t* WrT = WaT + 1024 * 512;
    bf16_t* XN = (bf16_t*)(ws + WS_XN); bf16_t* H = (bf16_t*)(ws + WS_R1);
    bf16_t* MIXb = (bf16_t*)(ws + WS_R1);
    bf16_t* G = (bf16_t*)(ws + WS_R1 + R1_G); bf16_t* Fb = (bf16_t*)(ws + WS_R1 + R1_F); bf16_t* X1b = (bf16_t*)(ws + WS_R1 + R1_X1); bf16_t* UH = (bf16_t*)(ws + WS_R1 + R1_UH); bf16_t* US = (bf16_t*)(ws + WS_R1 + R1_US);
    bf16_t* ST = (bf16_t*)(a.out + O_Y);
    float* Y = a.out + O_Y;
    const int lo = a.ph_lo, hi = a.ph_hi;
    volatile LAS unsigned* xst = (volatile LAS unsigned*)(lds + 131072 + 64);
    if (tid == 0) { xst[0] = 0u; xst[1] = 0u; }
    __syncthreads();
    XcdBarrier xbar; xbar.bar = (unsigned*)(ws + WS_BAR); xbar.x = 0; xbar.st = nullptr;
    if (hi - lo > 1) { xbar = xcd_barrier_post((unsigned*)(ws + WS_BAR), xst);
        grid.sync(); }
#ifndef PROBE_REP_MASK
#define PROBE_REP_MASK 0
#endif
#define IN(k) (lo <= (k) && (k) < hi)
#define REPS(k) (((PROBE_REP_MASK >> (k)) & 1) ? 2 : 1)
#define SEAM(k) do { if (IN(k) && IN((k) + 1)) xcd_barrier(xbar); } while (0)

    if (IN(0)) { p0_prologue(a, lds, tid, lane, wave); }
    SEAM(0);
    if (IN(1)) {
        pg8::Gemm g{XN, WinT, M, DIN, D, D}; pg8::StaticOrder S; S.init(M, DIN, nblk, blk);
        pg8::EpiH E{H, (const pg8::f32x2e*)(ws + WS_TABA), (const pg8::f32x2e*)(ws + WS_TABR)};
        pg8::gemm_phase<pg8::EpiH, pg8::StaticOrder, true, true>(lds, g, S, E);
    }
    SEAM(1);
    if (IN(2)) {
        for (int u = blk; u < 1024; u += nblk) { const int head = u & 7, qb = (u >> 3) & 31, b = u >> 8; attn_prompt_unit(H, a.sinks, lds, b, qb, head, tid, lane, wave); }
        for (int u = blk; u < 512; u += nblk) { const int h = u & 3, c = (u >> 2) & 31, b = u >> 7; ret_u_unit(H, ST, lds, b, c, h, tid, lane, wave); }
        for (int u = blk; u < 128; u += nblk) { attn_sample_unit(a, H, lds, u, tid, lane, wave); __syncthreads(); }
        for (int u = blk; u < 512; u += nblk) { ret_sample_unit(a, H, lds, u >> 2, u & 3, tid, lane, wave); }
        for (int e = blk * NTHREADS + tid; e < 4 * 128 * 128; e += nblk * NTHREADS) { const int gd = e & 127, r = (e >> 7) & 127, b = e >> 14; const size_t row = (size_t)b * TSEQ + TSEQ - 128 + r;
            a.out[O_KP + e] = bf2f(H[row * DIN + C_KA + gd]); a.out[O_VP + e] = bf2f(H[row * DIN + C_VA + gd]); }
    }
    SEAM(2);
    if (IN(3)) {
        for (int e4 = blk * NTHREADS + tid; e4 < 16 * 8192; e4 += nblk * NTHREADS) {
            const int bh = e4 >> 13, idx = (e4 & 8191) * 4, b = bh >> 2, h = bh & 3;
            const float gL = exp2f(128.f * ret_log2g(h));
            f32x4 S = {0.f, 0.f, 0.f, 0.f};
#pragma unroll 8
            for (int c = 0; c < 32; ++c) { bf16_t* p = ST + ((size_t)(b * 32 + c) * 4 + h) * 32768 + idx; const u32x2 uw = *(const u32x2*)p; u32x2 sw; sw.x = pk2(S.x, S.y); sw.y = pk2(S.z, S.w); *(u32x2*)p = sw;
                const f32x4 uu = {bflo(uw.x), bfhi(uw.x), bflo(uw.y), bfhi(uw.y)}; S = S * gL + uu; }
            *(f32x4*)(a.out + O_RP + (size_t)bh * 32768 + idx) = S;
        }
    }
    SEAM(3);
    if (IN(4)) {
        for (int u = blk; u < 512; u += nblk) { const int h = u & 3, c = (u >> 2) & 31, b = u >> 7; ret_out_unit(H, ST, lds, b, c, h, tid, lane, wave); }
    }
    SEAM(4);
    if (IN(5)) {
        { pg8::Gemm g{H + C_QA, WaT, MP, D, 512, DIN}; pg8::StaticOrder S; S.init(MP, D, nblk, blk);
          pg8::EpiGate<false> E{XN, H + C_GMA, DIN}; pg8::gemm_phase<pg8::EpiGate<false>, pg8::StaticOrder, true, true>(lds, g, S, E); }
        __syncthreads();
        { pg8::Gemm g{H + C_VR, WrT, MP, D, D, DIN}; pg8::StaticOrder S; S.init(MP, D, nblk, blk);
          pg8::EpiGate<true> E{XN, H + C_GMR, DIN}; pg8::gemm_phase<pg8::EpiGate<true>, pg8::StaticOrder, true, true>(lds, g, S, E); }
        for (int piece = blk; piece < 256; piece += nblk) {
            const int fr = lane & 15, fq = lane >> 4; const size_t prow = (size_t)MP + 32 * (piece >> 4); const size_t row = prow + 16 * (wave >> 2) + fr; const int pcol = 64 * (piece & 15), col0 = pcol + 16 * (wave & 3);
            const f32x4 aa = tail_gemm(H + prow * DIN + C_QA, DIN, WaT + (size_t)pcol * 512, 512, lds, tid, lane, wave, (f32x4){0.f, 0.f, 0.f, 0.f});
            const f32x4 ar = tail_gemm(H + prow * DIN + C_VR, DIN, WrT + (size_t)pcol * 1024, 1024, lds, tid, lane, wave, (f32x4){0.f, 0.f, 0.f, 0.f});
            const int cb = col0 + 4 * fq;
            const u32x2 ga = *(const u32x2*)(H + row * DIN + C_GMA + cb), gr = *(const u32x2*)(H + row * DIN + C_GMR + cb);
            u32x2 w; w.x = pk2(pg8::sigmoidf_(bflo(ga.x)) * aa[0] + pg8::sigmoidf_(bflo(gr.x)) * ar[0], pg8::sigmoidf_(bfhi(ga.x)) * aa[1] + pg8::sigmoidf_(bfhi(gr.x)) * ar[1]);
            w.y = pk2(pg8::sigmoidf_(bflo(ga.y)) * aa[2] + pg8::sigmoidf_(bflo(gr.y)) * ar[2], pg8::sigmoidf_(bfhi(ga.y)) * aa[3] + pg8::sigmoidf_(bfhi(gr.y)) * ar[3]);
            *(u32x2*)(XN + row * D + cb) = w;
        }
    }
    SEAM(5);
    if (IN(6)) {
        pg8::Gemm g{XN, WoT, MP, D, D, D}; pg8::StaticOrder S; S.init(MP, D, nblk, blk);
        pg8::EpiBf16<0> E{MIXb, D, nullptr, 0, 0, 1.f}; pg8::gemm_phase<pg8::EpiBf16<0>, pg8::StaticOrder, true, true>(lds, g, S, E);
        for (int piece = blk; piece < 256; piece += nblk) {
            const int fr = lane & 15, fq = lane >> 4; const size_t prow = (size_t)MP + 32 * (piece >> 4); const size_t row = prow + 16 * (wave >> 2) + fr; const int pcol = 64 * (piece & 15), col0 = pcol + 16 * (wave & 3);
            const f32x4 ac = tail_gemm(XN + prow * D, D, WoT + (size_t)pcol * 1024, 1024, lds, tid, lane, wave, (f32x4){0.f, 0.f, 0.f, 0.f});
            u32x2 w; w.x = pk2(ac[0], ac[1]); w.y = pk2(ac[2], ac[3]); *(u32x2*)(MIXb + row * D + col0 + 4 * fq) = w;
        }
    }
    SEAM(6);
    if (IN(7)) {
        f32x4 gpm[2][2], gpf[2][2];
#pragma unroll
        for (int j = 0; j < 2; ++j)
#pragma unroll
            for (int e = 0; e < 2; ++e) { gpm[j][e] = *((const f32x4*)a.g_post_mix + 2 * (lane + 64 * j) + e); gpf[j][e] = *((const f32x4*)a.g_pre_ffn + 2 * (lane + 64 * j) + e); }
        for (int p = blk * NWAVES + wave; p < M / 2; p += nblk * NWAVES) {
            u32x4 mb[2][2]; f32x4 xx[2][2][2];
#pragma unroll
            for (int rr = 0; rr < 2; ++rr) { const int m = 2 * p + rr; const float* xr = m < MP ? a.x_prompt + (size_t)m * D : a.x_sample + (size_t)(m - MP) * D;
#pragma unroll
                for (int j = 0; j < 2; ++j) { mb[rr][j] = *((const u32x4*)(MIXb + (size_t)m * D) + lane + 64 * j); xx[rr][j][0] = *((const f32x4*)xr + 2 * (lane + 64 * j)); xx[rr][j][1] = *((const f32x4*)xr + 2 * (lane + 64 * j) + 1); } }
            float mv[2][2][8]; float ss[2];
#pragma unroll
            for (int rr = 0; rr < 2; ++rr) { ss[rr] = 0.f;
#pragma unroll
                for (int j = 0; j < 2; ++j)
#pragma unroll
                    for (int q = 0; q < 4; ++q) { const unsigned w = mb[rr][j][q]; mv[rr][j][2 * q] = bflo(w); mv[rr][j][2 * q + 1] = bfhi(w); ss[rr] += mv[rr][j][2 * q] * mv[rr][j][2 * q] + mv[rr][j][2 * q + 1] * mv[rr][j][2 * q + 1]; } }
            ss[0] = wave_sum(ss[0]); ss[1] = wave_sum(ss[1]);
            float s2[2];
#pragma unroll
            for (int rr = 0; rr < 2; ++rr) { const float rstd = rsqrtf(ss[rr] * (1.f / D) + EPS); s2[rr] = 0.f;
#pragma unroll
                for (int j = 0; j < 2; ++j)
#pragma unroll
                    for (int q = 0; q < 8; ++q) { const float x1 = xx[rr][j][q >> 2][q & 3] + mv[rr][j][q] * rstd * gpm[j][q >> 2][q & 3]; mv[rr][j][q] = x1; s2[rr] += x1 * x1; } }
            s2[0] = wave_sum(s2[0]); s2[1] = wave_sum(s2[1]);
#pragma unroll
            for (int rr = 0; rr < 2; ++rr) { const int m = 2 * p + rr; const float rstd2 = rsqrtf(s2[rr] * (1.f / D) + EPS);
#pragma unroll
                for (int j = 0; j < 2; ++j) { u32x4 w1, w2;
#pragma unroll
                    for (int q = 0; q < 4; ++q) { const float a0 = mv[rr][j][2 * q], a1 = mv[rr][j][2 * q + 1]; w1[q] = pk2(a0, a1);
                        w2[q] = pk2(a0 * rstd2 * gpf[j][(2 * q) >> 2][(2 * q) & 3], a1 * rstd2 * gpf[j][(2 * q + 1) >> 2][(2 * q + 1) & 3]); }
                    *((u32x4*)(X1b + (size_t)m * D) + lane + 64 * j) = w1; *((u32x4*)(XN + (size_t)m * D) + lane + 64 * j) = w2; } }
        }
    }
    SEAM(7);
    if (IN(8)) {
        pg8::Gemm g{XN, WupT, M, F2, D, D}; pg8::StaticOrder S; S.init(M, F2, nblk, blk);
        pg8::EpiUp E{G, UH, US, a.out + O_CP, a.out + O_CS, a.conv_w, a.conv_b};
        pg8::gemm_phase<pg8::EpiUp, pg8::StaticOrder, true, true>(lds, g, S, E);
    }
    SEAM(8);
    if (IN(9)) {
        for (int task = blk * NWAVES + wave; task < 1024 * 6; task += nblk * NWAVES) {
            const int rt = task / 6, chunk = task % 6; const int ch = chunk * 512 + lane * 8;
            float ua[3][8], ub[3][8];
            int row;
#define LD8BF(dst, ptr) do { const u32x4 _w = *(const u32x4*)(ptr); dst[0] = bflo(_w.x); dst[1] = bfhi(_w.x); dst[2] = bflo(_w.y); dst[3] = bfhi(_w.y); dst[4] = bflo(_w.z); dst[5] = bfhi(_w.z); dst[6] = bflo(_w.w); dst[7] = bfhi(_w.w); } while (0)
#define LD8F(dst, ptr) do { const f32x4 _a = *(const f32x4*)(ptr), _b = *(const f32x4*)((ptr) + 4); dst[0] = _a.x; dst[1] = _a.y; dst[2] = _a.z; dst[3] = _a.w; dst[4] = _b.x; dst[5] = _b.y; dst[6] = _b.z; dst[7] = _b.w; } while (0)
#define ZERO8(dst) do { _Pragma("unroll") for (int _i = 0; _i < 8; ++_i) dst[_i] = 0.f; } while (0)
            if (rt < 512) {
                const int grp = rt >> 1, k = rt & 1; row = grp * 64 + k; const int t = row & 4095;
                const bf16_t* u0 = UH + (size_t)(grp * 4 + 2 + k) * F2;
                LD8BF(ua[2], u0 + ch); LD8BF(ub[2], u0 + DFF + ch);
                if (t >= 1) { const bf16_t* u1 = (k == 0) ? UH + (size_t)((grp - 1) * 4 + 1) * F2 : UH + (size_t)(grp * 4 + 2) * F2; LD8BF(ua[1], u1 + ch); LD8BF(ub[1], u1 + DFF + ch); } else { ZERO8(ua[1]); ZERO8(ub[1]); }
                if (t >= 2) { const bf16_t* u2 = UH + (size_t)((grp - 1) * 4 + k) * F2; LD8BF(ua[0], u2 + ch); LD8BF(ub[0], u2 + DFF + ch); } else { ZERO8(ua[0]); ZERO8(ub[0]); }
            } else {
                const int sr = rt - 512, b = sr >> 2, t = sr & 3; row = MP + sr;
#pragma unroll
                for (int tap = 0; tap < 3; ++tap) { const int e = t + tap;
                    if (e < 2) { const float* cp = a.state_conv + ((size_t)b * 2 + e) * F2; LD8F(ua[tap], cp + ch); LD8F(ub[tap], cp + DFF + ch); }
                    else { const bf16_t* up = US + (size_t)(b * 4 + e - 2) * F2; LD8BF(ua[tap], up + ch); LD8BF(ub[tap], up + DFF + ch); } }
            }
            float wa[3][8], wb[3][8], ba[8], bb[8];
#pragma unroll
            for (int tap = 0; tap < 3; ++tap) { LD8F(wa[tap], a.conv_w + (size_t)tap * F2 + ch); LD8F(wb[tap], a.conv_w + (size_t)tap * F2 + DFF + ch); }
            LD8F(ba, a.conv_b + ch); LD8F(bb, a.conv_b + DFF + ch);
            float gg[8];
#pragma unroll
            for (int i = 0; i < 8; ++i) { const float ca = ba[i] + wa[0][i] * ua[0][i] + wa[1][i] * ua[1][i] + wa[2][i] * ua[2][i], cb = bb[i] + wb[0][i] * ub[0][i] + wb[1][i] * ub[1][i] + wb[2][i] * ub[2][i];
                gg[i] = pg8::gelu_tanh(ca) * cb; }
            u32x4 w; w.x = pk2(gg[0], gg[1]); w.y = pk2(gg[2], gg[3]); w.z = pk2(gg[4], gg[5]); w.w = pk2(gg[6], gg[7]);
            *(u32x4*)(G + (size_t)row * DFF + ch) = w;
        }
    }
    SEAM(9);
    if (IN(10)) {
        pg8::Gemm g{G, WdnT, MP, D, DFF, DFF}; pg8::StaticOrder S; S.init(MP, D, nblk, blk);
        pg8::EpiBf16<0> E{Fb, D, nullptr, 0, 0, 1.f}; pg8::gemm_phase<pg8::EpiBf16<0>, pg8::StaticOrder, true, true>(lds, g, S, E);
        for (int piece = blk; piece < 256; piece += nblk) {
            const int fr = lane & 15, fq = lane >> 4; const size_t prow = (size_t)MP + 32 * (piece >> 4); const size_t row = prow + 16 * (wave >> 2) + fr; const int pcol = 64 * (piece & 15), col0 = pcol + 16 * (wave & 3);
            const f32x4 ac = tail_gemm(G + prow * DFF, DFF, WdnT + (size_t)pcol * DFF, DFF, lds, tid, lane, wave, (f32x4){0.f, 0.f, 0.f, 0.f});
            u32x2 w; w.x = pk2(ac[0], ac[1]); w.y = pk2(ac[2], ac[3]); *(u32x2*)(Fb + row * D + col0 + 4 * fq) = w;
        }
    }
    SEAM(10);
    if (IN(11)) {
        f32x4 gpo[2][2];
#pragma unroll
        for (int j = 0; j < 2; ++j)
#pragma unroll
            for (int e = 0; e < 2; ++e) gpo[j][e] = *((const f32x4*)a.g_post_ffn + 2 * (lane + 64 * j) + e);
        for (int p = blk * NWAVES + wave; p < M / 2; p += nblk * NWAVES) {
            u32x4 fb[2][2], xb[2][2];
#pragma unroll
            for (int rr = 0; rr < 2; ++rr) { const int m = 2 * p + rr;
#pragma unroll
                for (int j = 0; j < 2; ++j) { fb[rr][j] = *((const u32x4*)(Fb + (size_t)m * D) + lane + 64 * j); xb[rr][j] = *((const u32x4*)(X1b + (size_t)m * D) + lane + 64 * j); } }
            float ss[2];
#pragma unroll
            for (int rr = 0; rr < 2; ++rr) { ss[rr] = 0.f;
#pragma unroll
                for (int j = 0; j < 2; ++j)
#pragma unroll
                    for (int q = 0; q < 4; ++q) { const unsigned w = fb[rr][j][q]; ss[rr] += bflo(w) * bflo(w) + bfhi(w) * bfhi(w); } }
            ss[0] = wave_sum(ss[0]); ss[1] = wave_sum(ss[1]);
#pragma unroll
            for (int rr = 0; rr < 2; ++rr) { const int m = 2 * p + rr; const float rstd = rsqrtf(ss[rr] * (1.f / D) + EPS);
#pragma unroll
                for (int j = 0; j < 2; ++j)
#pragma unroll
                    for (int e = 0; e < 2; ++e) { f32x4 y;
#pragma unroll
                        for (int q = 0; q < 2; ++q) { const unsigned fw = fb[rr][j][2 * e + q], xw = xb[rr][j][2 * e + q];
                            y[2 * q] = bflo(xw) + bflo(fw) * rstd * gpo[j][e][2 * q]; y[2 * q + 1] = bfhi(xw) + bfhi(fw) * rstd * gpo[j][e][2 * q + 1]; }
                        *((f32x4*)(Y + (size_t)m * D) + 2 * (lane + 64 * j) + e) = y; } }
        }
    }
#undef IN
#undef SEAM
}

#ifndef MK_SPLIT
#define MK_SPLIT 0
#endif
extern "C" void kernel_launch(void* const* d_in, const int* in_sizes, int n_in, void* d_out, int out_size, void* d_ws, size_t ws_size, hipStream_t stream) {
    static int grid = 0;
    if (grid == 0) {
        int dev = 0, cus = 0, per_cu = 0;
        if (hipGetDevice(&dev) != hipSuccess || hipDeviceGetAttribute(&cus, hipDeviceAttributeMultiprocessorCount, dev) != hipSuccess) { fprintf(stderr, "kernel_launch: device query failed\n"); grid = -1; return; }
        if (hipFuncSetAttribute((const void*)fwd_megakernel, hipFuncAttributeMaxDynamicSharedMemorySize, LDS_BYTES) != hipSuccess) { fprintf(stderr, "kernel_launch: hipFuncSetAttribute failed\n"); grid = -1; return; }
        if (hipOccupancyMaxActiveBlocksPerMultiprocessor(&per_cu, (const void*)fwd_megakernel, NTHREADS, LDS_BYTES) != hipSuccess || per_cu < 1) { fprintf(stderr, "kernel_launch: occupancy query says %d\n", per_cu); per_cu = 1; }
        (void)hipGetLastError();
        grid = cus * 1;
        if (ws_size < 256 * MiB || out_size != (int)O_END || n_in != 19) fprintf(stderr, "kernel_launch: unexpected sizes ws %zu out %d n_in %d\n", ws_size, out_size, n_in);
    }
    if (grid < 0) return;
    Args a{};
    a.x_prompt = (const float*)d_in[0]; a.x_sample = (const float*)d_in[1]; a.cache_k = (const float*)d_in[2]; a.cache_v = (const float*)d_in[3]; a.state_ret = (const float*)d_in[4];
    a.state_conv = (const float*)d_in[5]; a.w_in = (const float*)d_in[6]; a.sinks = (const float*)d_in[7]; a.w_a = (const float*)d_in[8]; a.w_r = (const float*)d_in[9]; a.w_o = (const float*)d_in[10];
    a.g_pre_mix = (const float*)d_in[11]; a.g_post_mix = (const float*)d_in[12]; a.g_pre_ffn = (const float*)d_in[13]; a.g_post_ffn = (const float*)d_in[14];
    a.w_up = (const float*)d_in[15]; a.conv_w = (const float*)d_in[16]; a.conv_b = (const float*)d_in[17]; a.w_down = (const float*)d_in[18];
    a.out = (float*)d_out; a.ws = (unsigned char*)d_ws;
#if MK_SPLIT
    for (int ph = 0; ph < 12; ++ph) { a.ph_lo = ph; a.ph_hi = ph + 1; hipLaunchKernelGGL(fwd_megakernel, dim3(grid), dim3(NTHREADS), LDS_BYTES, stream, a); }
#else
    a.ph_lo = 0; a.ph_hi = 12;
    if (hipMemsetAsync((unsigned char*)d_ws + WS_BAR, 0, 16384, stream) != hipSuccess) { fprintf(stderr, "kernel_launch: memset of the barrier words failed\n"); return; }
    void* args[] = {&a};
    const hipError_t e = hipLaunchCooperativeKernel((const void*)fwd_megakernel, dim3(grid), dim3(NTHREADS), args, LDS_BYTES, stream);
    if (e != hipSuccess) fprintf(stderr, "kernel_launch: cooperative launch failed: %s (grid %d)\n", hipGetErrorString(e), grid);
#endif
}
```

Measured before the change: 958.5 us.

## Fuse attention and retention projection GEMMs into one two-segment accumulation

The two back-to-back projection GEMMs (attention branch via WaT, retention branch via WrT) are merged into one scheduled pass. Each output tile accumulates the attention segment, rescales the accumulator in registers by the ratio of the two sigmoid gates, then keeps accumulating the retention segment and applies the retention gate once in the final epilogue. This removes the intermediate bf16 write and read-modify-write of the merged output and one full phase of tile scheduling. The cost is extra exp work in the mid epilogue, gate clamping for safe division, a padded WaT layout (ldb 1024) and rounding that differs slightly from before.

```diff
diff --git a/kernel.hip b/kernel.hip
--- a/kernel.hip
+++ b/kernel.hip
@@ -16,8 +16,8 @@
 __host__ __device__ __forceinline__ void stage_rc(int b, int& R, int& C) { const int st = b / 1024, sb = b % 1024, swz = sb ^ (((sb >> 9) & 1) << 5); R = (st >> 1) * 16 + swz / 64; C = (st & 1) * 32 + (swz % 64) / 2; }
 __host__ __device__ __forceinline__ int perm32(int rho) { const int n = rho >> 4, i = rho & 15; return 8 * (i >> 2) + 4 * n + (i & 3); }
 
-struct Unit { int pm, pn; };
-struct Gemm { const bf16_t* A; const bf16_t* Bt; int M, N, K, lda; };
+struct Unit { int pm, pn, seg; };
+struct Gemm { const bf16_t* A; const bf16_t* Bt; int M, N, K, lda; int ldb = 0; const bf16_t* A2 = nullptr; const bf16_t* Bt2 = nullptr; int K2 = 0; };
 
 struct StaticOrder {
     int nM, nN, nwg, G, c;
@@ -26,11 +26,16 @@
         const long L = (long)i * G + c; if (L >= nwg) return false;
         int wgid = (int)L; { const int q = nwg / NXCD, r = nwg % NXCD, xcd = wgid % NXCD, off = wgid / NXCD; wgid = (xcd < r ? xcd * (q + 1) : r * (q + 1) + (xcd - r) * q) + off; }
         const int nig = WGM * nN, gid = wgid / nig, fm = gid * WGM, gsz = (nM - fm) < WGM ? (nM - fm) : WGM;
-        u.pm = fm + ((wgid % nig) % gsz); u.pn = (wgid % nig) / gsz; return true;
+        u.pm = fm + ((wgid % nig) % gsz); u.pn = (wgid % nig) / gsz; u.seg = 0; return true;
     }
     __device__ __forceinline__ void a_ready(const Unit&) const {}
     __device__ __forceinline__ void done(const Unit&) const {}
 };
+struct TwoSegOrder { StaticOrder so;
+    __host__ __device__ bool next(int i, Unit& u) const { const bool ok = so.next(i >> 1, u); u.seg = i & 1; return ok; }
+    __device__ __forceinline__ void a_ready(const Unit&) const {}
+    __device__ __forceinline__ void done(const Unit&) const {} };
+
 
 __device__ __forceinline__ unsigned cvt_pk_bf16(float lo, float hi) { unsigned r; asm volatile("v_cvt_pk_bf16_f32 %0, %1, %2" : "=v"(r) : "v"(lo), "v"(hi)); return r; }
 typedef float f32x2 __attribute__((ext_vector_type(2)));
@@ -45,7 +50,7 @@
 }
 
 template <int ACT  > struct EpiBf16 {
-    static constexpr bool PERM = true, AFTER_DRAIN = false; static_assert(ACT == 0 || ACT == 1, "EpiBf16: ACT is 0 (none) or 1 (gelu_pk)");
+    static constexpr bool PERM = true, AFTER_DRAIN = false, TWO_SEG = false; static_assert(ACT == 0 || ACT == 1, "EpiBf16: ACT is 0 (none) or 1 (gelu_pk)");
     bf16_t* O; int ldc; const float* bias; int split_cols; size_t split_stride; float scale0;
     __device__ __forceinline__ void operator()(const f32x4 (&acc)[2][2][4][2], const Unit& u, int wr, int wc, int fr, int fq) const {
         const int row0 = u.pm * BM + wr * 64 + fr; int colt = u.pn * BM; bf16_t* base = O;
@@ -77,7 +82,7 @@
 constexpr int E_MP = 16384, E_DIN = 5888;
 
 struct EpiH {
-    static constexpr bool PERM = true, AFTER_DRAIN = false;
+    static constexpr bool PERM = true, AFTER_DRAIN = false, TWO_SEG = false;
     bf16_t* H; const f32x2e* tabA; const f32x2e* tabR;
     __device__ __forceinline__ void operator()(const f32x4 (&acc)[2][2][4][2], const Unit& u, int wr, int wc, int fr, int fq) const {
         const int pn = u.pn;
@@ -126,7 +131,7 @@
 };
 
 template <bool ADD> struct EpiGate {
-    static constexpr bool PERM = true, AFTER_DRAIN = false;
+    static constexpr bool PERM = true, AFTER_DRAIN = false, TWO_SEG = false;
     bf16_t* T; const bf16_t* gate; int ldg;
     __device__ __forceinline__ void operator()(const f32x4 (&acc)[2][2][4][2], const Unit& u, int wr, int wc, int fr, int fq) const {
         const int row0 = u.pm * BM + wr * 64 + fr, col0 = u.pn * BM + wc * 32 + 8 * fq;
@@ -154,8 +159,53 @@
     }
 };
 
+struct EpiGate2 {
+    static constexpr bool PERM = true, AFTER_DRAIN = false, TWO_SEG = true;
+    bf16_t* T; const bf16_t* ga; const bf16_t* gr; int ldg;
+    __device__ __forceinline__ void mid(f32x4 (&acc)[2][2][4][2], const Unit& u, int wr, int wc, int fr, int fq) const {
+        const int row0 = u.pm * BM + wr * 64 + fr, col0 = u.pn * BM + wc * 32 + 8 * fq;
+#pragma unroll
+        for (int ai = 0; ai < 2; ++ai)
+#pragma unroll
+            for (int m = 0; m < 4; ++m) {
+                const int row = row0 + ai * HALF + m * 16;
+#pragma unroll
+                for (int bj = 0; bj < 2; ++bj) {
+                    const u32x4 aw = *(const u32x4*)(ga + (size_t)row * ldg + col0 + bj * HALF), rw = *(const u32x4*)(gr + (size_t)row * ldg + col0 + bj * HALF);
+#pragma unroll
+                    for (int j = 0; j < 4; ++j) {
+                        const float a0 = fminf(fmaxf(bf_lo(aw[j]), -30.f), 30.f), a1 = fminf(fmaxf(bf_hi(aw[j]), -30.f), 30.f), r0 = fminf(fmaxf(bf_lo(rw[j]), -30.f), 30.f), r1 = fminf(fmaxf(bf_hi(rw[j]), -30.f), 30.f);
+                        const float q0 = (1.0f + __expf(-r0)) * __builtin_amdgcn_rcpf(1.0f + __expf(-a0)), q1 = (1.0f + __expf(-r1)) * __builtin_amdgcn_rcpf(1.0f + __expf(-a1));
+                        acc[ai][bj][m][j >> 1][(j & 1) * 2] *= q0; acc[ai][bj][m][j >> 1][(j & 1) * 2 + 1] *= q1;
+                    }
+                }
+            }
+    }
+    __device__ __forceinline__ void operator()(const f32x4 (&acc)[2][2][4][2], const Unit& u, int wr, int wc, int fr, int fq) const {
+        const int row0 = u.pm * BM + wr * 64 + fr, col0 = u.pn * BM + wc * 32 + 8 * fq;
+#pragma unroll
+        for (int ai = 0; ai < 2; ++ai)
+#pragma unroll
+            for (int m = 0; m < 4; ++m) {
+                const int row = row0 + ai * HALF + m * 16;
+#pragma unroll
+                for (int bj = 0; bj < 2; ++bj) {
+                    const u32x4 rw = *(const u32x4*)(gr + (size_t)row * ldg + col0 + bj * HALF);
+                    float o[8];
+#pragma unroll
+                    for (int j = 0; j < 4; ++j) {
+                        const float r0 = fminf(fmaxf(bf_lo(rw[j]), -30.f), 30.f), r1 = fminf(fmaxf(bf_hi(rw[j]), -30.f), 30.f);
+                        o[2 * j] = acc[ai][bj][m][j >> 1][(j & 1) * 2] * __builtin_amdgcn_rcpf(1.0f + __expf(-r0)); o[2 * j + 1] = acc[ai][bj][m][j >> 1][(j & 1) * 2 + 1] * __builtin_amdgcn_rcpf(1.0f + __expf(-r1));
+                    }
+                    u32x4 w; w.x = cvt_pk_bf16(o[0], o[1]); w.y = cvt_pk_bf16(o[2], o[3]); w.z = cvt_pk_bf16(o[4], o[5]); w.w = cvt_pk_bf16(o[6], o[7]);
+                    *(u32x4*)(T + (size_t)row * 1024 + col0 + bj * HALF) = w;
+                }
+            }
+    }
+};
+
 struct EpiF32 {
-    static constexpr bool PERM = true, AFTER_DRAIN = false;
+    static constexpr bool PERM = true, AFTER_DRAIN = false, TWO_SEG = false;
     float* O;
     __device__ __forceinline__ void operator()(const f32x4 (&acc)[2][2][4][2], const Unit& u, int wr, int wc, int fr, int fq) const {
         const int row0 = u.pm * BM + wr * 64 + fr, col0 = u.pn * BM + wc * 32 + 8 * fq;
@@ -174,7 +224,7 @@
 __device__ __forceinline__ float dpp_ror2(float x) { return __builtin_bit_cast(float, __builtin_amdgcn_update_dpp(0, __builtin_bit_cast(int, x), 0x122, 0xf, 0xf, false)); }
 __device__ __forceinline__ float gelu_tanh(float x) { const float u2 = 1.5957691216057308f * (x + 0.044715f * x * x * x); return x * __builtin_amdgcn_rcpf(1.0f + __expf(-u2)); }
 struct EpiUp {
-    static constexpr bool PERM = true, AFTER_DRAIN = false;
+    static constexpr bool PERM = true, AFTER_DRAIN = false, TWO_SEG = false;
     bf16_t* G; bf16_t* UH; bf16_t* US; float* conv_prompt; float* conv_sample; const float* conv_w; const float* conv_b;
     __device__ __forceinline__ void operator()(const f32x4 (&acc)[2][2][4][2], const Unit& u, int wr, int wc, int fr, int fq) const {
         const int row0 = u.pm * BM + wr * 64 + fr;
@@ -240,13 +290,13 @@
 template <class Epi, class Sched, bool ALIGN_EPI = false, bool SP2 = false>
 __device__ __forceinline__ void gemm_phase(PG8_LAS unsigned char* lds, const Gemm g, const Sched& S, const Epi& E) {
     const int tid = threadIdx.x, wid = __builtin_amdgcn_readfirstlane(tid >> 6), lane = tid & 63, wr = wid >> 2, wc = wid & 3, fr = lane & 15, fq = lane >> 4;
-    const int K = g.K, nt = K / BK, lda = g.lda;
+    const int K = g.K, lda = g.lda, ldb = g.ldb ? g.ldb : g.K;
     unsigned voffA[2], voffB[2];
 #pragma unroll
     for (int i = 0; i < 2; ++i) { int R, C; stage_rc(tid * 16 + i * 8192, R, C); const int Rb = Epi::PERM ? ((R & ~31) + perm32(R & 31)) : R;
-        voffA[i] = (unsigned)(R * lda + C) * 2u; voffB[i] = (unsigned)(Rb * K + C) * 2u; }
+        voffA[i] = (unsigned)(R * lda + C) * 2u; voffB[i] = (unsigned)(Rb * ldb + C) * 2u; }
     const size_t kstep = (size_t)(BK * 2);
-    const size_t hstepA = (size_t)HALF * lda * 2, hstepB = (size_t)HALF * K * 2;
+    const size_t hstepA = (size_t)HALF * lda * 2, hstepB = (size_t)HALF * ldb * 2;
     const size_t tstepA = 2 * hstepA, tstepB = 2 * hstepB;
     const unsigned ldsw = (unsigned)wid * 1024u;
     const int aoff = lds_byte(wr * 64 + fr, fq * 8), boff = lds_byte(wc * 32 + fr, fq * 8);
@@ -274,7 +324,7 @@
 #pragma unroll
                 for (int n = 0; n < 2; ++n) acc[a][b][m][n] = (f32x4){0.f, 0.f, 0.f, 0.f};
     bf16x8 At[4][2], B0[2][2], B1[2][2];
-    const char* cA = (const char*)g.A + (size_t)cur.pm * tstepA; const char* cB = (const char*)g.Bt + (size_t)cur.pn * tstepB;
+    const char* cA = (const char*)(cur.seg ? g.A2 : g.A) + (size_t)cur.pm * tstepA; const char* cB = (const char*)(cur.seg ? g.Bt2 : g.Bt) + (size_t)cur.pn * tstepB;
     S.a_ready(cur);
     if constexpr (SP2) {
         PG8_STAGE(PG8_SB(0, 0), cB, voffB); PG8_STAGE(PG8_SB(0, 1), cB + hstepB, voffB); PG8_STAGE(PG8_SA(0, 0), cA, voffA); PG8_STAGE(PG8_SA(0, 1), cA + hstepA, voffA);
@@ -291,7 +341,8 @@
     }
     for (;;) {
         const bool has_next = S.next(ui + 1, nxt);
-        const char* nA = has_next ? (const char*)g.A + (size_t)nxt.pm * tstepA : cA; const char* nB = has_next ? (const char*)g.Bt + (size_t)nxt.pn * tstepB : cB;
+        const char* nA = has_next ? (const char*)(nxt.seg ? g.A2 : g.A) + (size_t)nxt.pm * tstepA : cA; const char* nB = has_next ? (const char*)(nxt.seg ? g.Bt2 : g.Bt) + (size_t)nxt.pn * tstepB : cB;
+        const int nt = (cur.seg ? g.K2 : K) / BK;
         for (int t = 0; t < nt; t += 2) {
             const bool last = (t == nt - 2);
             const char* a1 = cA + (size_t)(t + 1) * kstep;
@@ -327,8 +378,11 @@
             }
         }
         if constexpr (ALIGN_EPI) { if (wr == 0) PG8_BAR; }
-        if constexpr (!Epi::AFTER_DRAIN) { E(acc, cur, wr, wc, fr, fq); S.done(cur); }
+        bool keep_acc = false;
+        if constexpr (Epi::TWO_SEG) { if (cur.seg == 0) { E.mid(acc, cur, wr, wc, fr, fq); keep_acc = true; } else { E(acc, cur, wr, wc, fr, fq); } }
+        else if constexpr (!Epi::AFTER_DRAIN) { E(acc, cur, wr, wc, fr, fq); S.done(cur); }
         if (!has_next) break;
+        if (!keep_acc) {
 #pragma unroll
         for (int a = 0; a < 2; ++a)
 #pragma unroll
@@ -337,6 +391,7 @@
                 for (int m = 0; m < 4; ++m)
 #pragma unroll
                     for (int n = 0; n < 2; ++n) acc[a][b][m][n] = (f32x4){0.f, 0.f, 0.f, 0.f};
+        }
         cur = nxt; cA = nA; cB = nB; ++ui;
         if constexpr (ALIGN_EPI) { if (wr == 1) PG8_BAR; }
     }
@@ -408,7 +463,8 @@
 }
 __device__ __forceinline__ bf16x8 cat8(u32x2 a, u32x2 b) { const u32x4 w = {a.x, a.y, b.x, b.y}; return __builtin_bit_cast(bf16x8, w); }
 
-__device__ __forceinline__ void p0_transpose_item(const float* W, int K, int N, bf16_t* WT, int k0, int n0, int drow0, LAS float* scr, int lane) {
+__device__ __forceinline__ void p0_transpose_item(const float* W, int K, int N, bf16_t* WT, int k0, int n0, int drow0, LAS float* scr, int lane, int ldk = 0) {
+    if (ldk == 0) ldk = K;
     f32x4 wv[8];
 #pragma unroll
     for (int i = 0; i < 8; ++i) wv[i] = *(const f32x4*)(W + (size_t)(k0 + 8 * i + (lane >> 3)) * N + n0 + 4 * (lane & 7));
@@ -419,7 +475,7 @@
 #pragma unroll
     for (int j = 0; j < 4; ++j) { const int n = (lane >> 3) + 8 * j; const LAS float* s = scr + (8 * c) * 33 + n;
         u32x4 o; o.x = pk2(s[0 * 33], s[1 * 33]); o.y = pk2(s[2 * 33], s[3 * 33]); o.z = pk2(s[4 * 33], s[5 * 33]); o.w = pk2(s[6 * 33], s[7 * 33]);
-        *(u32x4*)(WT + (size_t)(drow0 + n) * K + k0 + 8 * c) = o; }
+        *(u32x4*)(WT + (size_t)(drow0 + n) * ldk + k0 + 8 * c) = o; }
     asm volatile("s_waitcnt lgkmcnt(0)" ::: "memory");
 }
 __device__ __forceinline__ void rms_row_to_bf16(const float* xrow, const float* g, bf16_t* orow, int lane) {
@@ -437,13 +493,13 @@
     LAS float* scr = (LAS float*)(lds + wave * 16384);
     const int gw = blockIdx.x * NWAVES + wave, NGW = gridDim.x * NWAVES;
     bf16_t* WinT = (bf16_t*)(ws + WS_WIN); bf16_t* WupT = (bf16_t*)(ws + WS_WUP); bf16_t* WdnT = (bf16_t*)(ws + WS_WDN);
-    bf16_t* WoT = (bf16_t*)(a.out + O_CS); bf16_t* WaT = WoT + 1024 * 1024; bf16_t* WrT = WaT + 1024 * 512;
+    bf16_t* WoT = (bf16_t*)(a.out + O_CS); bf16_t* WaT = WoT + 1024 * 1024; bf16_t* WrT = WaT + 1024 * 1024;
     constexpr int I_IN = 16 * (DIN / 32), I_A = 8 * 32, I_R = 16 * 32, I_O = 16 * 32, I_UP = 16 * (F2 / 32), I_DN = 48 * 32;
     constexpr int NITEMS = I_IN + I_A + I_R + I_O + I_UP + I_DN;
     for (int it = gw; it < NITEMS; it += NGW) {
         int r = it;
         if (r < I_IN) { const int nb = r % (DIN / 32), kb = r / (DIN / 32); p0_transpose_item(a.w_in, D, DIN, WinT, 64 * kb, 32 * nb, 32 * nb, scr, lane); continue; } r -= I_IN;
-        if (r < I_A) { const int nb = r % 32, kb = r / 32; p0_transpose_item(a.w_a, 512, D, WaT, 64 * kb, 32 * nb, 32 * nb, scr, lane); continue; } r -= I_A;
+        if (r < I_A) { const int nb = r % 32, kb = r / 32; p0_transpose_item(a.w_a, 512, D, WaT, 64 * kb, 32 * nb, 32 * nb, scr, lane, 1024); continue; } r -= I_A;
         if (r < I_R) { const int nb = r % 32, kb = r / 32; p0_transpose_item(a.w_r, D, D, WrT, 64 * kb, 32 * nb, 32 * nb, scr, lane); continue; } r -= I_R;
         if (r < I_O) { const int nb = r % 32, kb = r / 32; p0_transpose_item(a.w_o, D, D, WoT, 64 * kb, 32 * nb, 32 * nb, scr, lane); continue; } r -= I_O;
         if (r < I_UP) { const int nb = r % (F2 / 32), kb = r / (F2 / 32); const int n0 = 32 * nb;
@@ -751,14 +807,15 @@
     __syncthreads();
 }
 
-__device__ __forceinline__ f32x4 tail_gemm(const bf16_t* A, int lda, const bf16_t* Bt, int K, LAS unsigned char* lds, int tid, int lane, int wave, f32x4 acc) {
+__device__ __forceinline__ f32x4 tail_gemm(const bf16_t* A, int lda, const bf16_t* Bt, int K, LAS unsigned char* lds, int tid, int lane, int wave, f32x4 acc, int ldb = 0) {
+    if (ldb == 0) ldb = K;
     const int fr = lane & 15, fq = lane >> 4, nc = K / 512;
     LAS unsigned char* Ai = lds; LAS unsigned char* Bi = lds + 33280;
     u32x4 ra[4], rb[8];
 #pragma unroll
     for (int i = 0; i < 4; ++i) { const int id = tid + NTHREADS * i; ra[i] = *(const u32x4*)(A + (size_t)(id >> 6) * lda + (id & 63) * 8); }
 #pragma unroll
-    for (int i = 0; i < 8; ++i) { const int id = tid + NTHREADS * i; rb[i] = *(const u32x4*)(Bt + (size_t)(id >> 6) * K + (id & 63) * 8); }
+    for (int i = 0; i < 8; ++i) { const int id = tid + NTHREADS * i; rb[i] = *(const u32x4*)(Bt + (size_t)(id >> 6) * ldb + (id & 63) * 8); }
 #pragma nounroll
     for (int c = 0; c < nc; ++c) {
 #pragma unroll
@@ -770,7 +827,7 @@
 #pragma unroll
             for (int i = 0; i < 4; ++i) { const int id = tid + NTHREADS * i; ra[i] = *(const u32x4*)(A + (size_t)(id >> 6) * lda + (c + 1) * 512 + (id & 63) * 8); }
 #pragma unroll
-            for (int i = 0; i < 8; ++i) { const int id = tid + NTHREADS * i; rb[i] = *(const u32x4*)(Bt + (size_t)(id >> 6) * K + (c + 1) * 512 + (id & 63) * 8); }
+            for (int i = 0; i < 8; ++i) { const int id = tid + NTHREADS * i; rb[i] = *(const u32x4*)(Bt + (size_t)(id >> 6) * ldb + (c + 1) * 512 + (id & 63) * 8); }
         }
         const LAS unsigned char* ap = Ai + (16 * (wave >> 2) + fr) * 1040 + fq * 16; const LAS unsigned char* bp = Bi + (16 * (wave & 3) + fr) * 1040 + fq * 16;
 #pragma unroll
@@ -857,7 +914,7 @@
     const int nblk = gridDim.x, blk = blockIdx.x;
     unsigned char* ws = a.ws;
     bf16_t* WinT = (bf16_t*)(ws + WS_WIN); bf16_t* WupT = (bf16_t*)(ws + WS_WUP); bf16_t* WdnT = (bf16_t*)(ws + WS_WDN);
-    bf16_t* WoT = (bf16_t*)(a.out + O_CS); bf16_t* WaT = WoT + 1024 * 1024; bf16_t* WrT = WaT + 1024 * 512;
+    bf16_t* WoT = (bf16_t*)(a.out + O_CS); bf16_t* WaT = WoT + 1024 * 1024; bf16_t* WrT = WaT + 1024 * 1024;
     bf16_t* XN = (bf16_t*)(ws + WS_XN); bf16_t* H = (bf16_t*)(ws + WS_R1);
     bf16_t* MIXb = (bf16_t*)(ws + WS_R1);
     bf16_t* G = (bf16_t*)(ws + WS_R1 + R1_G); bf16_t* Fb = (bf16_t*)(ws + WS_R1 + R1_F); bf16_t* X1b = (bf16_t*)(ws + WS_R1 + R1_X1); bf16_t* UH = (bf16_t*)(ws + WS_R1 + R1_UH); bf16_t* US = (bf16_t*)(ws + WS_R1 + R1_US);
@@ -911,14 +968,12 @@
     }
     SEAM(4);
     if (IN(5)) {
-        { pg8::Gemm g{H + C_QA, WaT, MP, D, 512, DIN}; pg8::StaticOrder S; S.init(MP, D, nblk, blk);
-          pg8::EpiGate<false> E{XN, H + C_GMA, DIN}; pg8::gemm_phase<pg8::EpiGate<false>, pg8::StaticOrder, true, true>(lds, g, S, E); }
+        { pg8::Gemm g{H + C_QA, WaT, MP, D, 512, DIN, 1024, H + C_VR, WrT, 1024}; pg8::TwoSegOrder S; S.so.init(MP, D, nblk, blk);
+          pg8::EpiGate2 E{XN, H + C_GMA, H + C_GMR, DIN}; pg8::gemm_phase<pg8::EpiGate2, pg8::TwoSegOrder, true, true>(lds, g, S, E); }
         __syncthreads();
-        { pg8::Gemm g{H + C_VR, WrT, MP, D, D, DIN}; pg8::StaticOrder S; S.init(MP, D, nblk, blk);
-          pg8::EpiGate<true> E{XN, H + C_GMR, DIN}; pg8::gemm_phase<pg8::EpiGate<true>, pg8::StaticOrder, true, true>(lds, g, S, E); }
         for (int piece = blk; piece < 256; piece += nblk) {
             const int fr = lane & 15, fq = lane >> 4; const size_t prow = (size_t)MP + 32 * (piece >> 4); const size_t row = prow + 16 * (wave >> 2) + fr; const int pcol = 64 * (piece & 15), col0 = pcol + 16 * (wave & 3);
-            const f32x4 aa = tail_gemm(H + prow * DIN + C_QA, DIN, WaT + (size_t)pcol * 512, 512, lds, tid, lane, wave, (f32x4){0.f, 0.f, 0.f, 0.f});
+            const f32x4 aa = tail_gemm(H + prow * DIN + C_QA, DIN, WaT + (size_t)pcol * 1024, 512, lds, tid, lane, wave, (f32x4){0.f, 0.f, 0.f, 0.f}, 1024);
             const f32x4 ar = tail_gemm(H + prow * DIN + C_VR, DIN, WrT + (size_t)pcol * 1024, 1024, lds, tid, lane, wave, (f32x4){0.f, 0.f, 0.f, 0.f});
             const int cb = col0 + 4 * fq;
             const u32x2 ga = *(const u32x2*)(H + row * DIN + C_GMA + cb), gr = *(const u32x2*)(H + row * DIN + C_GMR + cb);
```

Measured after the change: 948.8 us. No clear change (-1.0%).
